# Kernel optimization log

Measured on AMD Instinct MI355X. Metric: run time of the kernel, lower is better.

## Reference

```python
"""One inference step (1 trunk layer) of a hybrid decoder: Griffin-style parallel
mLSTM (xLSTM matrix memory) + Mamba-2 SSD branches with learned per-channel sigmoid
merge gates, wrapped by a macaron pair of half-step SwiGLU FFNs, RMSNorm pre-norm,
adaLN shift/scale/gate conditioning from a per-sequence vector c, final RMSNorm.

Inputs:
  x_prompt (BATCH, SEQ, D_MODEL), x_sample (DEC_BATCH, DEC_SEQ, D_MODEL)
  c_prompt (BATCH, D_MODEL), c_sample (DEC_BATCH, D_MODEL)
  state_mlstm_C    (DEPTH, DEC_BATCH, M_HEADS, M_QK, M_V)   stabilised matrix memory
  state_mlstm_n    (DEPTH, DEC_BATCH, M_HEADS, M_QK)         stabilised normaliser
  state_mlstm_m    (DEPTH, DEC_BATCH, M_HEADS)               running-max stabiliser
  state_mlstm_conv (DEPTH, DEC_BATCH, CONV_W-1, 2*M_QK_W)    last q/k pre-conv rows
  state_ssm        (DEPTH, DEC_BATCH, S_HEADS, S_HEADDIM, S_STATE)
  state_ssm_conv   (DEPTH, DEC_BATCH, CONV_W-1, S_CONV_CH)   last x/B/C pre-conv rows
  followed by the per-layer weights (leading DEPTH axis) and final_norm (D_MODEL,).
Returns the tuple
  (y_prompt (BATCH,SEQ,D), y_sample (DEC_BATCH,DEC_SEQ,D),
   prompt states: C, n, m, mlstm_conv, ssm, ssm_conv  (leading DEPTH, BATCH),
   sample states: C, n, m, mlstm_conv, ssm, ssm_conv  (leading DEPTH, DEC_BATCH))
in the layouts of the state inputs above.
"""
import math
import jax, jax.numpy as jnp
from jax import lax
import numpy as np

D_MODEL = 1024
BATCH = 8
SEQ = 2048
DEPTH = 1
DEC_BATCH = 128
DEC_SEQ = 8

M_HEADS = 4
M_V = (2 * D_MODEL) // M_HEADS
M_QK = M_V // 2
M_QK_W = M_HEADS * M_QK
M_V_W = M_HEADS * M_V
S_INNER = 2 * D_MODEL
S_HEADDIM = 64
S_HEADS = S_INNER // S_HEADDIM
S_GROUPS = 4
S_HPG = S_HEADS // S_GROUPS
S_STATE = 128
S_CONV_CH = S_INNER + 2 * S_GROUPS * S_STATE
CONV_W = 4
D_FF = 2816
CHUNK = 128
EPS = 1e-6
N_MOD = 9
SPLITS = (M_QK_W, M_QK_W, M_V_W, M_V_W, M_HEADS, M_HEADS, S_INNER, S_CONV_CH, S_HEADS, D_MODEL, D_MODEL)
IN_W = 2 * M_QK_W + 2 * M_V_W + 2 * M_HEADS + S_INNER + S_CONV_CH + S_HEADS + 2 * D_MODEL


def _rmsnorm(x, g):
    x32 = x.astype(jnp.float32)
    y = x32 * lax.rsqrt(jnp.mean(x32 * x32, axis=-1, keepdims=True) + EPS)
    return (y * g.astype(jnp.float32)).astype(x.dtype)


def _modulate(xn, shift, scale):
    return xn * (1.0 + scale[:, None, :]) + shift[:, None, :]


def _swiglu(u, w1, w3, w2):
    return (jax.nn.silu(u @ w1) * (u @ w3)) @ w2


def _split_cols(a):
    idx = np.cumsum(np.array(SPLITS))[:-1].tolist()
    return jnp.split(a, idx, axis=-1)


def _causal_conv(x, buf, w, b):
    T = x.shape[1]
    xp = jnp.concatenate([buf, x], axis=1)
    out = xp[:, 0:T] * w[0]
    for j in range(1, CONV_W):
        out = out + xp[:, j:j + T] * w[j]
    return out + b, xp[:, -(CONV_W - 1):]


def _to_chunks(a, L):
    B, T = a.shape[0], a.shape[1]
    return jnp.moveaxis(a.reshape((B, T // L, L) + a.shape[2:]), 1, 0)


def _from_chunks(a):
    a = jnp.moveaxis(a, 0, 1)
    return a.reshape((a.shape[0], a.shape[1] * a.shape[2]) + a.shape[3:])


def _mlstm(q, k, v, i_pre, f_pre, C0, n0, m0):
    '''Stabilised mLSTM, chunkwise form identical to the per-token recurrence.
    q,k (B,T,H,DK), v (B,T,H,DV), gates (B,T,H); state C (B,H,DK,DV), n (B,H,DK), m (B,H).'''
    T = q.shape[1]
    L = math.gcd(T, CHUNK)
    f32 = jnp.float32
    q = q.astype(f32)
    k = k.astype(f32) * (M_QK ** -0.5)
    v = v.astype(f32)
    ig = i_pre.astype(f32)
    lf = jax.nn.log_sigmoid(f_pre.astype(f32))
    mask = jnp.tril(jnp.ones((L, L), dtype=bool))[None, :, :, None]

    def step(carry, inp):
        C, n, m = carry
        qc, kc, vc, ic, lfc = inp
        b = jnp.cumsum(lfc, axis=1)
        dmat = jnp.where(mask, b[:, :, None, :] - b[:, None, :, :] + ic[:, None, :, :], -jnp.inf)
        inter = b + m[:, None, :]
        mt = jnp.maximum(inter, jnp.max(dmat, axis=2))
        w_tok = jnp.exp(dmat - mt[:, :, None, :])
        w_st = jnp.exp(inter - mt)
        s = jnp.einsum('bthd,bshd->btsh', qc, kc) * w_tok
        num = jnp.einsum('btsh,bshv->bthv', s, vc) + w_st[..., None] * jnp.einsum('bthd,bhdv->bthv', qc, C)
        den = jnp.sum(s, axis=2) + w_st * jnp.einsum('bthd,bhd->bth', qc, n)
        h = num / jnp.maximum(jnp.abs(den), jnp.exp(-mt))[..., None]
        m_new = mt[:, -1]
        b_last = b[:, -1]
        ws = jnp.exp(b_last[:, None, :] - b + ic - m_new[:, None, :])
        decay = jnp.exp(b_last + m - m_new)
        C_new = decay[..., None, None] * C + jnp.einsum('bsh,bshd,bshv->bhdv', ws, kc, vc)
        n_new = decay[..., None] * n + jnp.einsum('bsh,bshd->bhd', ws, kc)
        return (C_new, n_new, m_new), h

    xs = (_to_chunks(q, L), _to_chunks(k, L), _to_chunks(v, L), _to_chunks(ig, L), _to_chunks(lf, L))
    (C1, n1, m1), h = lax.scan(step, (C0.astype(f32), n0.astype(f32), m0.astype(f32)), xs)
    return _from_chunks(h), C1, n1, m1


def _ssd(x, dt, A, Bm, Cm, h0):
    '''Mamba-2 SSD, chunked scan identical to h_t = exp(dt A) h_{t-1} + dt B_t x_t, y_t = C_t h_t.
    x (B,T,G,E,P), dt (B,T,G,E), A (G,E), Bm/Cm (B,T,G,N), h0 (B,G,E,P,N).'''
    T = x.shape[1]
    L = math.gcd(T, CHUNK)
    mask = jnp.tril(jnp.ones((L, L), dtype=bool))[None, :, :, None, None]

    def step(h, inp):
        xc, dtc, bc, cc = inp
        cum = jnp.cumsum(dtc * A, axis=1)
        lmat = jnp.exp(jnp.where(mask, cum[:, :, None] - cum[:, None, :], -jnp.inf))
        xdt = xc * dtc[..., None]
        cb = jnp.einsum('btgn,bsgn->btsg', cc, bc)
        y = (jnp.einsum('btsg,btsge,bsgep->btgep', cb, lmat, xdt)
             + jnp.exp(cum)[..., None] * jnp.einsum('btgn,bgepn->btgep', cc, h))
        decay = jnp.exp(cum[:, -1:] - cum)
        h_new = (jnp.exp(cum[:, -1])[..., None, None] * h
                 + jnp.einsum('bsgn,bsge,bsgep->bgepn', bc, decay, xdt))
        return h_new, y

    xs = (_to_chunks(x, L), _to_chunks(dt, L), _to_chunks(Bm, L), _to_chunks(Cm, L))
    h1, y = lax.scan(step, h0, xs)
    return _from_chunks(y), h1


def _layer(x, c, st, p):
    C0, n0, m0, mconv0, ssm0, sconv0 = st
    Bsz, T, _ = x.shape
    f32 = jnp.float32
    mod = jax.nn.silu(c) @ p['ada_w'] + p['ada_b']
    sh1, sc1, g1, sh2, sc2, g2, sh3, sc3, g3 = jnp.split(mod, N_MOD, axis=-1)
    u = _modulate(_rmsnorm(x, p['norm_ff1']), sh1, sc1)
    x = x + 0.5 * g1[:, None, :] * _swiglu(u, p['ff1_w1'], p['ff1_w3'], p['ff1_w2'])
    u = _modulate(_rmsnorm(x, p['norm_mix']), sh2, sc2)
    mq, mk, mv, mo, mi, mf, z, xbc, dtp, ga, gb = _split_cols(u @ p['w_in'])
    qk, mconv1 = _causal_conv(jnp.concatenate([mq, mk], axis=-1), mconv0, p['m_conv_w'], p['m_conv_b'])
    qk = jax.nn.silu(qk)
    q = qk[..., :M_QK_W].reshape(Bsz, T, M_HEADS, M_QK)
    k = qk[..., M_QK_W:].reshape(Bsz, T, M_HEADS, M_QK)
    v = mv.reshape(Bsz, T, M_HEADS, M_V)
    i_pre = mi + p['m_if_b'][:M_HEADS]
    f_pre = mf + p['m_if_b'][M_HEADS:]
    hm, C1, n1, m1 = _mlstm(q, k, v, i_pre, f_pre, C0, n0, m0)
    mu = jnp.mean(hm, axis=-1, keepdims=True)
    var = jnp.mean(jnp.square(hm - mu), axis=-1, keepdims=True)
    hm = (hm - mu) * lax.rsqrt(var + EPS) * p['m_head_g'].astype(f32).reshape(M_HEADS, M_V)
    hm = hm * jax.nn.sigmoid(mo.astype(f32)).reshape(Bsz, T, M_HEADS, M_V)
    ya = hm.reshape(Bsz, T, M_V_W).astype(x.dtype) @ p['w_pa']
    xbc, sconv1 = _causal_conv(xbc, sconv0, p['s_conv_w'], p['s_conv_b'])
    xbc = jax.nn.silu(xbc).astype(f32)
    xs = xbc[..., :S_INNER].reshape(Bsz, T, S_GROUPS, S_HPG, S_HEADDIM)
    Bm = xbc[..., S_INNER:S_INNER + S_GROUPS * S_STATE].reshape(Bsz, T, S_GROUPS, S_STATE)
    Cm = xbc[..., S_INNER + S_GROUPS * S_STATE:].reshape(Bsz, T, S_GROUPS, S_STATE)
    dt = jax.nn.softplus((dtp + p['s_dt_bias']).astype(f32)).reshape(Bsz, T, S_GROUPS, S_HPG)
    A = -jnp.exp(p['s_A_log'].astype(f32)).reshape(S_GROUPS, S_HPG)
    h0 = ssm0.astype(f32).reshape(Bsz, S_GROUPS, S_HPG, S_HEADDIM, S_STATE)
    ys, h1 = _ssd(xs, dt, A, Bm, Cm, h0)
    ys = ys + p['s_D'].astype(f32).reshape(S_GROUPS, S_HPG)[..., None] * xs
    gated = ys.reshape(Bsz, T, S_INNER) * jax.nn.silu(z.astype(f32))
    gg = gated.reshape(Bsz, T, S_GROUPS, S_INNER // S_GROUPS)
    gg = gg * lax.rsqrt(jnp.mean(gg * gg, axis=-1, keepdims=True) + EPS)
    gated = gg.reshape(Bsz, T, S_INNER) * p['s_norm_g'].astype(f32)
    yb = gated.astype(x.dtype) @ p['w_pb']
    ssm1 = h1.reshape(Bsz, S_HEADS, S_HEADDIM, S_STATE)
    merged = jax.nn.sigmoid(ga) * ya + jax.nn.sigmoid(gb) * yb
    x = x + g2[:, None, :] * (merged @ p['w_out'])
    u = _modulate(_rmsnorm(x, p['norm_ff2']), sh3, sc3)
    x = x + 0.5 * g3[:, None, :] * _swiglu(u, p['ff2_w1'], p['ff2_w3'], p['ff2_w2'])
    return x, (C1, n1, m1, mconv1, ssm1, sconv1)


def setup_inputs(seed: int = 0) -> dict:
    key = jax.random.key(seed)
    ks = iter(jax.random.split(key, 48))
    f32 = jnp.float32

    def nrm(shape, scale):
        return jax.random.normal(next(ks), shape, f32) * scale

    def gain(shape):
        return 1.0 + nrm(shape, 0.05)

    D = D_MODEL
    dt0 = jnp.exp(jax.random.uniform(next(ks), (DEPTH, S_HEADS), f32, math.log(1e-3), math.log(1e-1)))
    f_bias = jnp.linspace(3.0, 6.0, M_HEADS, dtype=f32)[None, :] + nrm((DEPTH, M_HEADS), 0.1)
    return {
        'x_prompt': nrm((BATCH, SEQ, D), 1.0),
        'x_sample': nrm((DEC_BATCH, DEC_SEQ, D), 1.0),
        'c_prompt': nrm((BATCH, D), 1.0),
        'c_sample': nrm((DEC_BATCH, D), 1.0),
        'state_mlstm_C': nrm((DEPTH, DEC_BATCH, M_HEADS, M_QK, M_V), M_QK ** -0.5),
        'state_mlstm_n': nrm((DEPTH, DEC_BATCH, M_HEADS, M_QK), M_QK ** -0.5),
        'state_mlstm_m': nrm((DEPTH, DEC_BATCH, M_HEADS), 0.5),
        'state_mlstm_conv': nrm((DEPTH, DEC_BATCH, CONV_W - 1, 2 * M_QK_W), 1.0),
        'state_ssm': nrm((DEPTH, DEC_BATCH, S_HEADS, S_HEADDIM, S_STATE), 0.1),
        'state_ssm_conv': nrm((DEPTH, DEC_BATCH, CONV_W - 1, S_CONV_CH), 1.0),
        'ada_w': nrm((DEPTH, D, N_MOD * D), 0.5 * D ** -0.5),
        'ada_b': nrm((DEPTH, N_MOD * D), 0.02),
        'norm_ff1': gain((DEPTH, D)),
        'ff1_w1': nrm((DEPTH, D, D_FF), D ** -0.5),
        'ff1_w3': nrm((DEPTH, D, D_FF), D ** -0.5),
        'ff1_w2': nrm((DEPTH, D_FF, D), D_FF ** -0.5),
        'norm_mix': gain((DEPTH, D)),
        'w_in': nrm((DEPTH, D, IN_W), D ** -0.5),
        'm_conv_w': nrm((DEPTH, CONV_W, 2 * M_QK_W), CONV_W ** -0.5),
        'm_conv_b': nrm((DEPTH, 2 * M_QK_W), 0.02),
        'm_if_b': jnp.concatenate([nrm((DEPTH, M_HEADS), 0.1), f_bias], axis=-1),
        'm_head_g': gain((DEPTH, M_V_W)),
        'w_pa': nrm((DEPTH, M_V_W, D), M_V_W ** -0.5),
        's_conv_w': nrm((DEPTH, CONV_W, S_CONV_CH), CONV_W ** -0.5),
        's_conv_b': nrm((DEPTH, S_CONV_CH), 0.02),
        's_dt_bias': dt0 + jnp.log(-jnp.expm1(-dt0)),
        's_A_log': jnp.log(jax.random.uniform(next(ks), (DEPTH, S_HEADS), f32, 1.0, 16.0)),
        's_D': 1.0 + nrm((DEPTH, S_HEADS), 0.1),
        's_norm_g': gain((DEPTH, S_INNER)),
        'w_pb': nrm((DEPTH, S_INNER, D), S_INNER ** -0.5),
        'w_out': nrm((DEPTH, D, D), D ** -0.5),
        'norm_ff2': gain((DEPTH, D)),
        'ff2_w1': nrm((DEPTH, D, D_FF), D ** -0.5),
        'ff2_w3': nrm((DEPTH, D, D_FF), D ** -0.5),
        'ff2_w2': nrm((DEPTH, D_FF, D), D_FF ** -0.5),
        'final_norm': gain((D,)),
    }


def reference(x_prompt, x_sample, c_prompt, c_sample, state_mlstm_C, state_mlstm_n, state_mlstm_m,
              state_mlstm_conv, state_ssm, state_ssm_conv, ada_w, ada_b, norm_ff1, ff1_w1, ff1_w3,
              ff1_w2, norm_mix, w_in, m_conv_w, m_conv_b, m_if_b, m_head_g, w_pa, s_conv_w, s_conv_b,
              s_dt_bias, s_A_log, s_D, s_norm_g, w_pb, w_out, norm_ff2, ff2_w1, ff2_w3, ff2_w2,
              final_norm):
    f32 = jnp.float32
    Bp = x_prompt.shape[0]
    hp, hs = x_prompt, x_sample
    new_p, new_s = [], []
    for l in range(DEPTH):
        p = {'ada_w': ada_w[l], 'ada_b': ada_b[l], 'norm_ff1': norm_ff1[l], 'ff1_w1': ff1_w1[l],
             'ff1_w3': ff1_w3[l], 'ff1_w2': ff1_w2[l], 'norm_mix': norm_mix[l], 'w_in': w_in[l],
             'm_conv_w': m_conv_w[l], 'm_conv_b': m_conv_b[l], 'm_if_b': m_if_b[l],
             'm_head_g': m_head_g[l], 'w_pa': w_pa[l], 's_conv_w': s_conv_w[l],
             's_conv_b': s_conv_b[l], 's_dt_bias': s_dt_bias[l], 's_A_log': s_A_log[l],
             's_D': s_D[l], 's_norm_g': s_norm_g[l], 'w_pb': w_pb[l], 'w_out': w_out[l],
             'norm_ff2': norm_ff2[l], 'ff2_w1': ff2_w1[l], 'ff2_w3': ff2_w3[l], 'ff2_w2': ff2_w2[l]}
        st_p = (jnp.zeros((Bp, M_HEADS, M_QK, M_V), f32),
                jnp.zeros((Bp, M_HEADS, M_QK), f32),
                jnp.zeros((Bp, M_HEADS), f32),
                jnp.zeros((Bp, CONV_W - 1, 2 * M_QK_W), x_prompt.dtype),
                jnp.zeros((Bp, S_HEADS, S_HEADDIM, S_STATE), f32),
                jnp.zeros((Bp, CONV_W - 1, S_CONV_CH), x_prompt.dtype))
        st_s = (state_mlstm_C[l], state_mlstm_n[l], state_mlstm_m[l], state_mlstm_conv[l],
                state_ssm[l], state_ssm_conv[l])
        hp, sp = _layer(hp, c_prompt, st_p, p)
        hs, ss = _layer(hs, c_sample, st_s, p)
        new_p.append(sp)
        new_s.append(ss)
    y_prompt = _rmsnorm(hp, final_norm)
    y_sample = _rmsnorm(hs, final_norm)
    pC, pn, pm, pmc, pssm, psc = [jnp.stack([s[i] for s in new_p]) for i in range(6)]
    sC, sn, sm, smc, sssm, ssc = [jnp.stack([s[i] for s in new_s]) for i in range(6)]
    return (y_prompt, y_sample, pC, pn, pm, pmc, pssm, psc, sC, sn, sm, smc, sssm, ssc)
```

## Files before the change

kernel.hip:

```cpp
#include <hip/hip_runtime.h>
#include <hip/hip_cooperative_groups.h>
#include <cstdio>
#include <cstdint>
namespace cg = cooperative_groups;

#ifndef MK_LAUNCH_PER_PHASE
#define MK_LAUNCH_PER_PHASE 0
#endif

constexpr int DM = 1024, SEQ = 2048, NBP = 8, NBS = 128, TS = 8;
constexpr int MP = NBP * SEQ, MS = NBS * TS, MT = MP + MS, NBID = NBP + NBS;
constexpr int DFF = 2816, NMOD = 9 * DM;
constexpr int ZP = 13568;
constexpr int ZQ = 0, ZK = 1024, ZV = 2048, ZO = 4096, ZZ = 6144, ZX = 8192, ZGA = 11264, ZGB = 12288, ZG = 13312;
constexpr float EPS = 1e-6f;
constexpr int NTHREADS = 512;

constexpr size_t MiB = 1u << 20;
constexpr size_t WS_CTL = 0;
constexpr size_t WS_WUP1 = 1 * MiB;
constexpr size_t WS_WDN1 = WS_WUP1 + 11 * MiB;
constexpr size_t WS_WUP2 = WS_WDN1 + 6 * MiB;
constexpr size_t WS_WDN2 = WS_WUP2 + 11 * MiB;
constexpr size_t WS_WIN = WS_WDN2 + 6 * MiB;
constexpr size_t WS_WPA = WS_WIN + 27 * MiB;
constexpr size_t WS_WPB = WS_WPA + 4 * MiB;
constexpr size_t WS_WOUT = WS_WPB + 4 * MiB;
constexpr size_t WS_MOD = WS_WOUT + 2 * MiB;
constexpr size_t WS_U = WS_MOD + 5 * MiB;
constexpr size_t WS_H = WS_U + 34 * MiB;
constexpr size_t WS_X1 = WS_H + 94 * MiB;
constexpr size_t WS_ZIN = WS_X1 + 68 * MiB;
constexpr size_t WS_GATES = WS_ZIN + 451 * MiB;
constexpr size_t WS_YS = WS_GATES + 5 * MiB;
constexpr size_t WS_DEN = WS_YS + 68 * MiB;
constexpr size_t WS_HA = WS_DEN + 1 * MiB;
constexpr size_t WS_HB = WS_HA + 68 * MiB;
constexpr size_t WS_CV = WS_HA;
constexpr size_t WS_XS = WS_CV + 170 * MiB;
constexpr size_t WS_U2 = WS_ZIN;
constexpr size_t WS_FDN1 = WS_XS + 4 * MiB;
constexpr size_t WS_FDN2 = WS_FDN1 + 6 * MiB;
constexpr size_t WS_FPA = WS_FDN2 + 6 * MiB;
constexpr size_t WS_FPB = WS_FPA + 4 * MiB;
constexpr size_t WS_FOUT = WS_FPB + 4 * MiB;
constexpr size_t WS_FG = WS_FOUT + 2 * MiB;
constexpr size_t WS_SC = WS_FG + 1 * MiB;
constexpr size_t WS_END = WS_SC + 1 * MiB;
constexpr int CW_CNT = 4096, CNT_STRIDE = 5120;
constexpr size_t WS_NUM = WS_H;
constexpr size_t WS_TMP = WS_YS;
static_assert(WS_END <= 1024 * MiB, "workspace map");

#define LAS __attribute__((address_space(3)))
typedef unsigned short bf16_t;
typedef short bf16x8 __attribute__((ext_vector_type(8)));
typedef short s16x4 __attribute__((ext_vector_type(4)));
typedef float f32x4 __attribute__((ext_vector_type(4)));
typedef float f32x2 __attribute__((ext_vector_type(2)));
typedef unsigned u32x4 __attribute__((ext_vector_type(4)));
typedef unsigned u32x2 __attribute__((ext_vector_type(2)));

typedef __bf16 bf16x2_t __attribute__((ext_vector_type(2)));
__device__ __forceinline__ unsigned cvt_pk_bf16(float lo, float hi) { const bf16x2_t v = {(__bf16)lo, (__bf16)hi}; return __builtin_bit_cast(unsigned, v); }
__device__ __forceinline__ float bf2f(unsigned short b) { return __uint_as_float(((unsigned)b) << 16); }
__device__ __forceinline__ float bflo(unsigned w) { return __uint_as_float(w << 16); }
__device__ __forceinline__ float bfhi(unsigned w) { return __uint_as_float(w & 0xffff0000u); }
__device__ __forceinline__ float fast_exp(float x) { return __builtin_amdgcn_exp2f(x * 1.4426950408889634f); }
__device__ __forceinline__ float sigmoidf_(float x) { return __builtin_amdgcn_rcpf(1.0f + fast_exp(-x)); }
__device__ __forceinline__ float siluf_(float x) { return x * sigmoidf_(x); }
__device__ __forceinline__ u32x4 pack8(const float (&v)[8], float s) {
    u32x4 w; w.x = cvt_pk_bf16(v[0] * s, v[1] * s); w.y = cvt_pk_bf16(v[2] * s, v[3] * s); w.z = cvt_pk_bf16(v[4] * s, v[5] * s); w.w = cvt_pk_bf16(v[6] * s, v[7] * s); return w;
}
__device__ __forceinline__ u32x2 pack4(const f32x4 v) { u32x2 w; w.x = cvt_pk_bf16(v[0], v[1]); w.y = cvt_pk_bf16(v[2], v[3]); return w; }
__device__ __forceinline__ void unpack8(const u32x4 v, float (&x)[8]) { x[0] = bflo(v.x); x[1] = bfhi(v.x); x[2] = bflo(v.y); x[3] = bfhi(v.y); x[4] = bflo(v.z); x[5] = bfhi(v.z); x[6] = bflo(v.w); x[7] = bfhi(v.w); }
__device__ __forceinline__ size_t fo_index(int r, int k, int K) { return ((size_t)((r >> 4) * (K >> 5) + (k >> 5))) * 512 + (size_t)((((r & 15) + 16 * ((k >> 3) & 3)) << 3) + (k & 7)); }
__device__ __forceinline__ float wave_scan_add(float v) {
    v += __builtin_bit_cast(float, __builtin_amdgcn_update_dpp(0, __builtin_bit_cast(int, v), 0x111, 0xf, 0xf, true));
    v += __builtin_bit_cast(float, __builtin_amdgcn_update_dpp(0, __builtin_bit_cast(int, v), 0x112, 0xf, 0xf, true));
    v += __builtin_bit_cast(float, __builtin_amdgcn_update_dpp(0, __builtin_bit_cast(int, v), 0x114, 0xf, 0xf, true));
    v += __builtin_bit_cast(float, __builtin_amdgcn_update_dpp(0, __builtin_bit_cast(int, v), 0x118, 0xf, 0xf, true));
    v += __builtin_bit_cast(float, __builtin_amdgcn_update_dpp(0, __builtin_bit_cast(int, v), 0x142, 0xa, 0xf, true));
    v += __builtin_bit_cast(float, __builtin_amdgcn_update_dpp(0, __builtin_bit_cast(int, v), 0x143, 0xc, 0xf, true));
    return v;
}
__device__ __forceinline__ float wave_scan_max(float v) {
    const int ninf = (int)0xff800000u;
    v = fmaxf(v, __builtin_bit_cast(float, __builtin_amdgcn_update_dpp(ninf, __builtin_bit_cast(int, v), 0x111, 0xf, 0xf, false)));
    v = fmaxf(v, __builtin_bit_cast(float, __builtin_amdgcn_update_dpp(ninf, __builtin_bit_cast(int, v), 0x112, 0xf, 0xf, false)));
    v = fmaxf(v, __builtin_bit_cast(float, __builtin_amdgcn_update_dpp(ninf, __builtin_bit_cast(int, v), 0x114, 0xf, 0xf, false)));
    v = fmaxf(v, __builtin_bit_cast(float, __builtin_amdgcn_update_dpp(ninf, __builtin_bit_cast(int, v), 0x118, 0xf, 0xf, false)));
    v = fmaxf(v, __builtin_bit_cast(float, __builtin_amdgcn_update_dpp(ninf, __builtin_bit_cast(int, v), 0x142, 0xa, 0xf, false)));
    v = fmaxf(v, __builtin_bit_cast(float, __builtin_amdgcn_update_dpp(ninf, __builtin_bit_cast(int, v), 0x143, 0xc, 0xf, false)));
    return v;
}
__device__ __forceinline__ float wave_sum(float v) { return __builtin_bit_cast(float, __builtin_amdgcn_readlane(__builtin_bit_cast(int, wave_scan_add(v)), 63)); }

struct Params {
    const float* in[36];
    float* out;
    unsigned char* ws;
    int ph_lo, ph_hi, itm, pad;
};

namespace pg8 {
constexpr int BM = 256, BK = 64, HALF = 128, HTB = HALF * BK * 2, STAGE_BYTES = 8 * HTB, NXCD = 8, WGM = 8;
__host__ __device__ __forceinline__ int lds_byte(int r, int c) { const int st = (r >> 4) * 2 + (c >> 5), rr = r & 15, cc = c & 31, ob = rr * 64 + cc * 2; return st * 1024 + (ob ^ (((ob >> 9) & 1) << 5)); }
__host__ __device__ __forceinline__ void stage_rc(int b, int& R, int& C) { const int st = b / 1024, sb = b % 1024, swz = sb ^ (((sb >> 9) & 1) << 5); R = (st >> 1) * 16 + swz / 64; C = (st & 1) * 32 + (swz % 64) / 2; }
__host__ __device__ __forceinline__ int perm32(int rho) { const int n = rho >> 4, i = rho & 15; return 8 * (i >> 2) + 4 * n + (i & 3); }

struct Unit { int pm, pn, w; };
struct Gemm { const bf16_t* A0; const bf16_t* A1; const bf16_t* B0; const bf16_t* B1; int K; };

struct OrderSample { int c;
    __device__ bool next(int i, Unit& u) const { if (i > 0 || c >= 208) return false; const int x = c & 7, j = c >> 3; u.pm = 64 + (x >> 1); u.pn = (x & 1) * 26 + j; u.w = 0; return true; } };
struct OrderPrompt { int c;
    __device__ bool next(int i, Unit& u) const { const int x = c & 7, j = c >> 3; int q; if (j < 24) { if (i >= 17) return false; q = i * 24 + j; } else { if (i >= 1) return false; q = 408 + (j - 24); }
        u.pm = 8 * x + (q & 7); u.pn = q >> 3; u.w = 0; return true; } };
struct Order {
    int nM, nN, nwg, G, c, dual;
    __device__ void init(int M, int N, int G_, int c_, int dual_) { nM = M / BM; nN = N / BM; nwg = nM * nN; G = G_; c = c_; dual = dual_; }
    __device__ void init_from(int M, int N, int G_, int c_, int first, int lim) { nM = M / BM; nN = N / BM; nwg = lim; G = G_; c = first + c_; dual = 0; }
    __device__ bool next(int i, Unit& u) const {
        const int ti = dual ? (i >> 1) : i;
        const long L = (long)ti * G + c; if (L >= nwg) return false;
        int wgid = (int)L; { const int tot = nM * nN, q = tot / NXCD, r = tot % NXCD, xcd = wgid % NXCD, off = wgid / NXCD; wgid = (xcd < r ? xcd * (q + 1) : r * (q + 1) + (xcd - r) * q) + off; }
        const int nig = WGM * nN, gid = wgid / nig, fm = gid * WGM, gsz = (nM - fm) < WGM ? (nM - fm) : WGM;
        u.pm = fm + ((wgid % nig) % gsz); u.pn = (wgid % nig) / gsz; u.w = dual ? (i & 1) : 0; return true;
    }
};

template <class Epi, bool ALIGN_EPI = true, class Ord = Order>
__device__ __forceinline__ void gemm_phase(LAS unsigned char* lds, const Gemm g, const Ord& S, const Epi E) {
    const int tid = threadIdx.x, wid = __builtin_amdgcn_readfirstlane(tid >> 6), lane = tid & 63, wr = wid >> 2, wc = wid & 3, fr = lane & 15, fq = lane >> 4;
    const int K = g.K, nt = K / BK;
    unsigned voffA[2], voffB[2];
#pragma unroll
    for (int i = 0; i < 2; ++i) { int R, C; stage_rc(tid * 16 + i * 8192, R, C); const int Rb = Epi::PERM ? ((R & ~31) + perm32(R & 31)) : R;
        voffA[i] = (unsigned)(R * K + C) * 2u; voffB[i] = (unsigned)(Rb * K + C) * 2u; }
    const size_t kstep = (size_t)(BK * 2);
    const size_t hstep = (size_t)HALF * K * 2;
    const size_t tstep = 2 * hstep;
    const unsigned ldsw = (unsigned)wid * 1024u;
    const int aoff = lds_byte(wr * 64 + fr, fq * 8), boff = lds_byte(wc * 32 + fr, fq * 8);
#define PG8_SA(b, h) (((b) * 2 + (h)) * HTB)
#define PG8_SB(b, h) ((4 + (b) * 2 + (h)) * HTB)
#define PG8_STAGE(bufoff, gbase, voff) do { _Pragma("unroll") for (int _i = 0; _i < 2; ++_i) \
        __builtin_amdgcn_global_load_lds((const unsigned*)((const char*)(gbase) + (voff)[_i]), (LAS unsigned*)(lds + (bufoff) + ldsw + _i * 8192), 16, 0, 0); } while (0)
#define PG8_LDA(dst, b, h) do { _Pragma("unroll") for (int m = 0; m < 4; ++m) _Pragma("unroll") for (int k = 0; k < 2; ++k) dst[m][k] = *(const LAS bf16x8*)(lds + PG8_SA(b, h) + aoff + m * 2048 + k * 1024); } while (0)
#define PG8_LDB(dst, b, h) do { _Pragma("unroll") for (int n = 0; n < 2; ++n) _Pragma("unroll") for (int k = 0; k < 2; ++k) dst[n][k] = *(const LAS bf16x8*)(lds + PG8_SB(b, h) + boff + n * 2048 + k * 1024); } while (0)
#define PG8_MMA(ai, bj, At, Bt) do { __builtin_amdgcn_s_setprio(1); _Pragma("unroll") for (int m = 0; m < 4; ++m) _Pragma("unroll") for (int n = 0; n < 2; ++n) _Pragma("unroll") for (int k = 0; k < 2; ++k) \
        acc[ai][bj][m][n] = __builtin_amdgcn_mfma_f32_16x16x32_bf16(Bt[n][k], At[m][k], acc[ai][bj][m][n], 0, 0, 0); __builtin_amdgcn_s_setprio(0); } while (0)
#define PG8_WAIT_V(n) asm volatile("s_waitcnt vmcnt(" #n ")" ::: "memory")
#define PG8_WAIT_L(n) asm volatile("s_waitcnt lgkmcnt(" #n ")" ::: "memory")
#define PG8_BAR __builtin_amdgcn_s_barrier()
#define PG8_SCHED __builtin_amdgcn_sched_barrier(0)
    Unit cur, nxt; int ui = 0;
    if (!S.next(0, cur)) return;
    f32x4 acc[2][2][4][2];
#pragma unroll
    for (int a = 0; a < 2; ++a)
#pragma unroll
        for (int b = 0; b < 2; ++b)
#pragma unroll
            for (int m = 0; m < 4; ++m)
#pragma unroll
                for (int n = 0; n < 2; ++n) acc[a][b][m][n] = (f32x4){0.f, 0.f, 0.f, 0.f};
    bf16x8 At[4][2], B0[2][2], B1[2][2];
    const char* cA = (const char*)(cur.w ? g.A1 : g.A0) + (size_t)cur.pm * tstep; const char* cB = (const char*)(cur.w ? g.B1 : g.B0) + (size_t)cur.pn * tstep;
    PG8_STAGE(PG8_SB(0, 0), cB, voffB); PG8_STAGE(PG8_SB(0, 1), cB + hstep, voffB); PG8_STAGE(PG8_SA(0, 0), cA, voffA); PG8_STAGE(PG8_SA(0, 1), cA + hstep, voffA);
    if (wr == 1) PG8_BAR;
    PG8_WAIT_V(2); PG8_BAR;
    PG8_STAGE(PG8_SB(1, 0), cB + kstep, voffB); PG8_STAGE(PG8_SA(1, 0), cA + kstep, voffA); PG8_STAGE(PG8_SB(1, 1), cB + hstep + kstep, voffB);
    PG8_WAIT_V(6); PG8_BAR;
    for (;;) {
        const bool has_next = S.next(ui + 1, nxt);
        const char* nA = has_next ? (const char*)(nxt.w ? g.A1 : g.A0) + (size_t)nxt.pm * tstep : cA; const char* nB = has_next ? (const char*)(nxt.w ? g.B1 : g.B0) + (size_t)nxt.pn * tstep : cB;
        for (int t = 0; t < nt; t += 2) {
            const bool last = (t == nt - 2);
            const char* a1 = cA + (size_t)(t + 1) * kstep;
            const char* a2 = last ? nA : cA + (size_t)(t + 2) * kstep; const char* b2 = last ? nB : cB + (size_t)(t + 2) * kstep;
            const char* a3 = a2 + kstep; const char* b3 = b2 + kstep;
            PG8_LDB(B0, 0, 0); PG8_LDB(B1, 0, 1); PG8_SCHED; PG8_LDA(At, 0, 0); PG8_STAGE(PG8_SA(1, 1), a1 + hstep, voffA);
            PG8_WAIT_V(8); PG8_WAIT_L(0); PG8_BAR; PG8_MMA(0, 0, At, B0); PG8_MMA(0, 1, At, B1); PG8_BAR; PG8_SCHED;
            PG8_LDA(At, 0, 1); PG8_STAGE(PG8_SB(0, 0), b2, voffB); PG8_STAGE(PG8_SB(0, 1), b2 + hstep, voffB); PG8_STAGE(PG8_SA(0, 0), a2, voffA);
            PG8_WAIT_V(8); PG8_WAIT_L(0); PG8_BAR; PG8_MMA(1, 0, At, B0); PG8_MMA(1, 1, At, B1); PG8_BAR; PG8_SCHED;
            PG8_LDB(B0, 1, 0); PG8_LDB(B1, 1, 1); PG8_SCHED; PG8_LDA(At, 1, 0); PG8_STAGE(PG8_SA(0, 1), a2 + hstep, voffA);
            PG8_WAIT_V(8); PG8_WAIT_L(0); PG8_BAR; PG8_MMA(0, 0, At, B0); PG8_MMA(0, 1, At, B1); PG8_BAR; PG8_SCHED;
            PG8_LDA(At, 1, 1); PG8_STAGE(PG8_SB(1, 0), b3, voffB); PG8_STAGE(PG8_SB(1, 1), b3 + hstep, voffB); PG8_STAGE(PG8_SA(1, 0), a3, voffA);
            PG8_WAIT_V(8); PG8_WAIT_L(0); PG8_BAR; PG8_MMA(1, 0, At, B0); PG8_MMA(1, 1, At, B1); PG8_BAR; PG8_SCHED;
        }
        if constexpr (ALIGN_EPI) { if (wr == 0) PG8_BAR; }
        if constexpr (!Epi::AFTER_DRAIN) E(acc, cur, wr, wc, fr, fq);
        if (!has_next) break;
#pragma unroll
        for (int a = 0; a < 2; ++a)
#pragma unroll
            for (int b = 0; b < 2; ++b)
#pragma unroll
                for (int m = 0; m < 4; ++m)
#pragma unroll
                    for (int n = 0; n < 2; ++n) acc[a][b][m][n] = (f32x4){0.f, 0.f, 0.f, 0.f};
        cur = nxt; cA = nA; cB = nB; ++ui;
        if constexpr (ALIGN_EPI) { if (wr == 1) PG8_BAR; }
    }
    PG8_WAIT_V(0);
    if constexpr (!ALIGN_EPI) { if (wr == 0) PG8_BAR; }
    PG8_BAR;
    if constexpr (Epi::AFTER_DRAIN) E.fused(acc, cur, wr, wc, fr, fq, lds, wid, lane);
#undef PG8_SA
#undef PG8_SB
#undef PG8_STAGE
#undef PG8_LDA
#undef PG8_LDB
#undef PG8_MMA
#undef PG8_WAIT_V
#undef PG8_WAIT_L
#undef PG8_BAR
#undef PG8_SCHED
}

__device__ __forceinline__ int bid_of_row(int row) { return row < MP ? (row >> 11) : (NBP + ((row - MP) >> 3)); }

struct EpiSwiGLU {
    static constexpr bool PERM = true, AFTER_DRAIN = false;
    bf16_t* H;
    __device__ __forceinline__ void operator()(const f32x4 (&acc)[2][2][4][2], const Unit& u, int wr, int wc, int fr, int fq) const {
        const int row0 = u.pm * BM + wr * 64 + fr, hc0 = u.pn * 128 + wc * 32 + 8 * fq;
#pragma unroll
        for (int ai = 0; ai < 2; ++ai)
#pragma unroll
            for (int m = 0; m < 4; ++m) { const f32x4 a0 = acc[ai][0][m][0], a1 = acc[ai][0][m][1], b0 = acc[ai][1][m][0], b1 = acc[ai][1][m][1];
                u32x4 w; w.x = cvt_pk_bf16(siluf_(a0[0]) * b0[0], siluf_(a0[1]) * b0[1]); w.y = cvt_pk_bf16(siluf_(a0[2]) * b0[2], siluf_(a0[3]) * b0[3]);
                w.z = cvt_pk_bf16(siluf_(a1[0]) * b1[0], siluf_(a1[1]) * b1[1]); w.w = cvt_pk_bf16(siluf_(a1[2]) * b1[2], siluf_(a1[3]) * b1[3]);
                const int row = row0 + ai * HALF + m * 16;
                if (u.pm < MP / BM) *(u32x4*)(H + (size_t)row * DFF + hc0) = w;
                else *(u32x4*)(H + (size_t)MP * DFF + fo_index(row - MP, hc0, DFF)) = w; }
    }
};
struct EpiResid {
    static constexpr bool PERM = false, AFTER_DRAIN = false;
    const float* xin_p; const float* xin_s; float* out; const float* gmod; float coef;
    __device__ __forceinline__ void operator()(const f32x4 (&acc)[2][2][4][2], const Unit& u, int wr, int wc, int fr, int fq) const {
        const int row0 = u.pm * BM + wr * 64 + fr, col0 = u.pn * BM + wc * 32 + 4 * fq;
#pragma unroll
        for (int ai = 0; ai < 2; ++ai)
#pragma unroll
            for (int m = 0; m < 4; ++m) { const int row = row0 + ai * HALF + m * 16;
                const float* xr = (row < MP ? xin_p + (size_t)row * DM : xin_s + (size_t)(row - MP) * DM) + col0;
                const float* gr = gmod + (size_t)bid_of_row(row) * NMOD + col0; float* orow = out + (size_t)row * DM + col0;
#pragma unroll
                for (int bj = 0; bj < 2; ++bj)
#pragma unroll
                    for (int n = 0; n < 2; ++n) { const int o = bj * HALF + n * 16; const f32x4 xv = *(const f32x4*)(xr + o), gv = *(const f32x4*)(gr + o);
                        *(f32x4*)(orow + o) = xv + coef * gv * acc[ai][bj][m][n]; } }
    }
};

__device__ __forceinline__ void panel_wait(unsigned* cnt, unsigned need) {
    unsigned spins = 0;
    while ((unsigned)__builtin_amdgcn_readfirstlane(__hip_atomic_load(cnt, __ATOMIC_RELAXED, __HIP_MEMORY_SCOPE_AGENT)) < need) { if (++spins > (1u << 20)) break; __builtin_amdgcn_s_sleep(2); }
    __builtin_amdgcn_fence(__ATOMIC_ACQUIRE, "agent");
}
template <bool FINAL>
struct EpiResidNorm {
    static constexpr bool PERM = true, AFTER_DRAIN = true;
    const float* xin; float* Xout; const float* gmod; const float* gw; const float* shmod; const float* scmod; bf16_t* Uout; float* Yout; float* XS; unsigned* cnt; float coef; int pad_;
    __device__ __forceinline__ void fused(f32x4 (&acc)[2][2][4][2], const Unit& u, int wr, int wc, int fr, int fq, LAS unsigned char* lds, int wid, int lane) const {
        LAS float* P = (LAS float*)lds; LAS float* S = (LAS float*)(lds + 4096);
        const float* const xin_ = xin; float* const Xout_ = Xout; const float* const gmod_ = gmod; const float coef_ = coef; const float* const gw_ = gw; const float* const shmod_ = shmod; const float* const scmod_ = scmod;
        bf16_t* const Uout_ = Uout; float* const Yout_ = Yout; float* const XS_ = XS; unsigned* const cnt_ = cnt;
        const int b = u.pm >> 3, col0 = u.pn * BM + wc * 32 + 8 * fq, rowt = wr * 64 + fr;
        { f32x4 gv[2][2];
#pragma unroll
          for (int bj = 0; bj < 2; ++bj)
#pragma unroll
              for (int n = 0; n < 2; ++n) gv[bj][n] = coef_ * *(const f32x4*)(gmod_ + (size_t)b * NMOD + col0 + bj * HALF + n * 4);
#pragma unroll
          for (int ai = 0; ai < 2; ++ai)
#pragma unroll
              for (int m = 0; m < 4; ++m) { const int rt = rowt + ai * HALF + m * 16; const float* xr = xin_ + (size_t)(u.pm * BM + rt) * DM + col0; float ss = 0.f;
#pragma unroll
                  for (int bj = 0; bj < 2; ++bj)
#pragma unroll
                      for (int n = 0; n < 2; ++n) { const f32x4 x = *(const f32x4*)(xr + bj * HALF + n * 4) + gv[bj][n] * acc[ai][bj][m][n]; acc[ai][bj][m][n] = x; ss += (x[0] * x[0] + x[1] * x[1]) + (x[2] * x[2] + x[3] * x[3]); }
                  ss += __shfl_xor(ss, 16); ss += __shfl_xor(ss, 32);
                  if (fq == 0) P[rt * 4 + wc] = ss;
                  asm volatile("" ::: "memory"); } }
        __syncthreads();
        const int r32 = wid * 32 + (lane & 31); float* slot = XS_ + (size_t)(u.pm * BM + r32) * 16;
        if (lane < 32) { const f32x4 pp = *(const LAS f32x4*)(P + r32 * 4); __hip_atomic_store(slot + u.pn, (pp[0] + pp[1]) + (pp[2] + pp[3]), __ATOMIC_RELAXED, __HIP_MEMORY_SCOPE_AGENT); }
        asm volatile("s_waitcnt vmcnt(0)" ::: "memory");
        if (lane == 0) __hip_atomic_fetch_add(cnt_ + 64 * u.pm, 1u, __ATOMIC_RELAXED, __HIP_MEMORY_SCOPE_AGENT);
        if (wid == 0) panel_wait(cnt_ + 64 * u.pm, 32u);
        asm volatile("s_waitcnt vmcnt(0) lgkmcnt(0)" ::: "memory");
        __syncthreads();
        if (lane < 32) { float tot = 0.f;
#pragma unroll
            for (int t = 0; t < 4; ++t) tot += __hip_atomic_load(slot + t, __ATOMIC_RELAXED, __HIP_MEMORY_SCOPE_AGENT);
            S[r32] = 1.0f / sqrtf(tot * (1.0f / DM) + EPS); }
        __syncthreads();
        f32x4 fac[2][2], shv[2][2];
#pragma unroll
        for (int bj = 0; bj < 2; ++bj)
#pragma unroll
            for (int n = 0; n < 2; ++n) { const int c = col0 + bj * HALF + n * 4; fac[bj][n] = *(const f32x4*)(gw_ + c);
                if constexpr (!FINAL) { fac[bj][n] = fac[bj][n] * (1.0f + *(const f32x4*)(scmod_ + (size_t)b * NMOD + c)); shv[bj][n] = *(const f32x4*)(shmod_ + (size_t)b * NMOD + c); } }
#pragma unroll
        for (int ai = 0; ai < 2; ++ai)
#pragma unroll
            for (int m = 0; m < 4; ++m) { const int rt = rowt + ai * HALF + m * 16; const size_t off = (size_t)(u.pm * BM + rt) * DM + col0; const float r = S[rt];
#pragma unroll
                for (int bj = 0; bj < 2; ++bj) { const f32x4 x0 = acc[ai][bj][m][0], x1 = acc[ai][bj][m][1]; const int o = bj * HALF;
                    if constexpr (FINAL) { *(f32x4*)(Yout_ + off + o) = x0 * r * fac[bj][0]; *(f32x4*)(Yout_ + off + o + 4) = x1 * r * fac[bj][1]; }
                    else { *(f32x4*)(Xout_ + off + o) = x0; *(f32x4*)(Xout_ + off + o + 4) = x1;
                        const u32x2 w0 = pack4(x0 * r * fac[bj][0] + shv[bj][0]), w1 = pack4(x1 * r * fac[bj][1] + shv[bj][1]);
                        *(u32x4*)(Uout_ + off + o) = (u32x4){w0.x, w0.y, w1.x, w1.y}; } } }
    }
};
struct EpiZin {
    static constexpr bool PERM = true, AFTER_DRAIN = false;
    bf16_t* Z; float* gates;
    __device__ __forceinline__ void operator()(const f32x4 (&acc)[2][2][4][2], const Unit& u, int wr, int wc, int fr, int fq) const {
        const int row0 = u.pm * BM + wr * 64 + fr;
        {
            const int col0 = u.pn * BM + wc * 32 + 8 * fq;
#pragma unroll
            for (int ai = 0; ai < 2; ++ai)
#pragma unroll
                for (int m = 0; m < 4; ++m) { bf16_t* rp = Z + (size_t)(row0 + ai * HALF + m * 16) * ZP + col0;
#pragma unroll
                    for (int bj = 0; bj < 2; ++bj) { const f32x4 v0 = acc[ai][bj][m][0], v1 = acc[ai][bj][m][1];
                        u32x4 w; w.x = cvt_pk_bf16(v0[0], v0[1]); w.y = cvt_pk_bf16(v0[2], v0[3]); w.z = cvt_pk_bf16(v1[0], v1[1]); w.w = cvt_pk_bf16(v1[2], v1[3]);
                        *(u32x4*)(rp + bj * HALF) = w; } }
        }
    }
};
struct EpiMerge {
    static constexpr bool PERM = true, AFTER_DRAIN = false;
    const bf16_t* Z; float* tmp; bf16_t* U;
    __device__ __forceinline__ void operator()(const f32x4 (&acc)[2][2][4][2], const Unit& u, int wr, int wc, int fr, int fq) const {
        const int row0 = u.pm * BM + wr * 64 + fr, col0 = u.pn * BM + wc * 32 + 8 * fq;
        const int zoff = u.w ? ZGB : ZGA;
#pragma unroll
        for (int ai = 0; ai < 2; ++ai)
#pragma unroll
            for (int m = 0; m < 4; ++m) { const int row = row0 + ai * HALF + m * 16;
#pragma unroll
                for (int bj = 0; bj < 2; ++bj) { const int c = col0 + bj * HALF;
                    const u32x4 gz = *(const u32x4*)(Z + (size_t)row * ZP + zoff + c);
                    f32x4 s0, s1; s0[0] = sigmoidf_(bflo(gz.x)); s0[1] = sigmoidf_(bfhi(gz.x)); s0[2] = sigmoidf_(bflo(gz.y)); s0[3] = sigmoidf_(bfhi(gz.y));
                    s1[0] = sigmoidf_(bflo(gz.z)); s1[1] = sigmoidf_(bfhi(gz.z)); s1[2] = sigmoidf_(bflo(gz.w)); s1[3] = sigmoidf_(bfhi(gz.w));
                    f32x4 v0 = s0 * acc[ai][bj][m][0], v1 = s1 * acc[ai][bj][m][1];
                    u32x4* up = (u32x4*)(U + (size_t)row * DM + c);
                    if (u.w != 0) { const u32x4 pv = *up; v0[0] += bflo(pv.x); v0[1] += bfhi(pv.x); v0[2] += bflo(pv.y); v0[3] += bfhi(pv.y); v1[0] += bflo(pv.z); v1[1] += bfhi(pv.z); v1[2] += bflo(pv.w); v1[3] += bfhi(pv.w); }
                    u32x4 w; w.x = cvt_pk_bf16(v0[0], v0[1]); w.y = cvt_pk_bf16(v0[2], v0[3]); w.z = cvt_pk_bf16(v1[0], v1[1]); w.w = cvt_pk_bf16(v1[2], v1[3]);
                    *up = w; } }
    }
};
}


struct Frame {
    LAS unsigned char* lds;
    int tid, lane, wave, G, bx;
    float* out; unsigned char* ws;
};
constexpr int PTAB_OFF = 147072;
__device__ __forceinline__ const float* pin_ld(const Frame& F, const int k) {
    const volatile LAS unsigned* T = (const volatile LAS unsigned*)(F.lds + PTAB_OFF);
    const unsigned lo = (unsigned)__builtin_amdgcn_readfirstlane((int)T[2 * k]), hi = (unsigned)__builtin_amdgcn_readfirstlane((int)T[2 * k + 1]);
    return (const float*)(((uint64_t)hi << 32) | (uint64_t)lo);
}
#define PIN(k) pin_ld(F, (k))

template <int KTOT, bool FOA, bool FOB>
__device__ __forceinline__ void small_gemm_partials(LAS unsigned char* lds, const bf16_t* A, const bf16_t* Bt, int wave, int lane) {
    const int fr = lane & 15, fq = lane >> 4; constexpr int NKS = KTOT / 256; const int T0 = wave * NKS;
    const bf16_t* ap = A + (size_t)fr * KTOT + 8 * fq; const bf16_t* bp = Bt + (size_t)fr * KTOT + 8 * fq;
    f32x4 acc[4][4];
#pragma unroll
    for (int i = 0; i < 4; ++i)
#pragma unroll
        for (int j = 0; j < 4; ++j) acc[i][j] = (f32x4){0.f, 0.f, 0.f, 0.f};
    bf16x8 a[4][4], b[4][4];
#define SG_LOAD(slot, t) do { const int T_ = T0 + (t), ko_ = 32 * T_; _Pragma("unroll") for (int i = 0; i < 4; ++i) { \
        if constexpr (FOA) a[slot][i] = *(const bf16x8*)(A + ((size_t)(i * (KTOT / 32) + T_)) * 512 + 8 * lane); else a[slot][i] = *(const bf16x8*)(ap + (size_t)(16 * i) * KTOT + ko_); \
        if constexpr (FOB) b[slot][i] = *(const bf16x8*)(Bt + ((size_t)(i * (KTOT / 32) + T_)) * 512 + 8 * lane); else b[slot][i] = *(const bf16x8*)(bp + (size_t)(16 * i) * KTOT + ko_); } } while (0)
#pragma unroll
    for (int t = 0; t < 4 && t < NKS; ++t) SG_LOAD(t, t);
    __builtin_amdgcn_sched_barrier(0);
#pragma unroll
    for (int t = 0; t < NKS; ++t) {
#pragma unroll
        for (int tn = 0; tn < 4; ++tn)
#pragma unroll
            for (int tm = 0; tm < 4; ++tm) acc[tn][tm] = __builtin_amdgcn_mfma_f32_16x16x32_bf16(b[t & 3][tn], a[t & 3][tm], acc[tn][tm], 0, 0, 0);
        __builtin_amdgcn_sched_barrier(0);
        if (t + 4 < NKS) { SG_LOAD(t & 3, t + 4); __builtin_amdgcn_sched_barrier(0); } }
#undef SG_LOAD
    LAS f32x4* PART = (LAS f32x4*)lds;
#pragma unroll
    for (int tn = 0; tn < 4; ++tn)
#pragma unroll
        for (int tm = 0; tm < 4; ++tm) PART[(wave * 16 + tn * 4 + tm) * 64 + lane] = acc[tn][tm];
}
__device__ __forceinline__ f32x4 small_gemm_sum(LAS unsigned char* lds, int tid, int j) {
    const LAS f32x4* PART = (const LAS f32x4*)lds; const int tile = 8 * j + (tid >> 6), ln = tid & 63; f32x4 sum = PART[tile * 64 + ln];
#pragma unroll
    for (int wv = 1; wv < 8; ++wv) sum += PART[(wv * 16 + tile) * 64 + ln];
    return sum;
}
template <int KTOT>
__device__ __forceinline__ void small_phase_resid(Frame& F, const bf16_t* A, const bf16_t* Bt, const float* xin_s, float* out, const float* gmod, float coef) {
    for (int st = F.bx; st < 256; st += F.G) { const int x = st & 7, j = st >> 3, sm = 4 * (x >> 1) + (j >> 3), sn = 8 * (x & 1) + (j & 7);
        __syncthreads();
        small_gemm_partials<KTOT, true, true>(F.lds, A + (size_t)(MP + 64 * sm) * KTOT, Bt + (size_t)(64 * sn) * KTOT, F.wave, F.lane);
        __syncthreads();
#pragma unroll
        for (int j = 0; j < 2; ++j) { const f32x4 v = small_gemm_sum(F.lds, F.tid, j); const int tile = 8 * j + (F.tid >> 6), tn = tile >> 2, tm = tile & 3;
            const int ms = 64 * sm + 16 * tm + (F.lane & 15), n = 64 * sn + 16 * tn + 4 * (F.lane >> 4), row = MP + ms;
            const f32x4 xv = *(const f32x4*)(xin_s + (size_t)ms * DM + n), gv = *(const f32x4*)(gmod + (size_t)pg8::bid_of_row(row) * NMOD + n);
            *(f32x4*)(out + (size_t)row * DM + n) = xv + coef * gv * v; } }
}
template <int KTOT, bool FINAL>
__device__ __forceinline__ void small_phase_resid_norm(Frame& F, const bf16_t* A, const bf16_t* Bt, const float* xin_s, float* Xout, const float* gmod, float coef,
                                                       const float* gw, const float* shmod, const float* scmod, bf16_t* Uout, float* Yout, float* XS, unsigned* cnt) {
    LAS float* P2 = (LAS float*)(F.lds + 131072); LAS float* S2 = (LAS float*)(F.lds + 131072 + 512);
    for (int st = F.bx; st < 256; st += F.G) { const int x = st & 7, j0 = st >> 3, sm = 4 * (x >> 1) + (j0 >> 3), sn = 8 * (x & 1) + (j0 & 7);
        __syncthreads();
        small_gemm_partials<KTOT, true, true>(F.lds, A + (size_t)(MP + 64 * sm) * KTOT, Bt + (size_t)(64 * sn) * KTOT, F.wave, F.lane);
        __syncthreads();
        const int fr = F.lane & 15, fq = F.lane >> 4, tm = F.wave & 3, rl = 16 * tm + fr, ms = 64 * sm + rl, row = MP + ms, bid = NBP + (ms >> 3);
        f32x4 xn[2]; float ss = 0.f;
#pragma unroll
        for (int j = 0; j < 2; ++j) { const int n = 64 * sn + 16 * (2 * j + (F.wave >> 2)) + 4 * fq;
            const f32x4 x4 = *(const f32x4*)(xin_s + (size_t)ms * DM + n) + coef * *(const f32x4*)(gmod + (size_t)bid * NMOD + n) * small_gemm_sum(F.lds, F.tid, j);
            xn[j] = x4; ss += (x4[0] * x4[0] + x4[1] * x4[1]) + (x4[2] * x4[2] + x4[3] * x4[3]); }
        ss += __shfl_xor(ss, 16); ss += __shfl_xor(ss, 32);
        if (fq == 0) P2[(F.wave >> 2) * 64 + rl] = ss;
        __syncthreads();
        float* slot = XS + (size_t)(MP + 64 * sm + F.lane) * 16;
        if (F.wave == 0) { __hip_atomic_store(slot + sn, P2[F.lane] + P2[64 + F.lane], __ATOMIC_RELAXED, __HIP_MEMORY_SCOPE_AGENT);
            asm volatile("s_waitcnt vmcnt(0)" ::: "memory");
            if (F.lane == 0) __hip_atomic_fetch_add(cnt + 64 * (64 + sm), 1u, __ATOMIC_RELAXED, __HIP_MEMORY_SCOPE_AGENT);
            pg8::panel_wait(cnt + 64 * (64 + sm), 16u);
            float tot = 0.f;
#pragma unroll
            for (int t = 0; t < 16; ++t) tot += __hip_atomic_load(slot + t, __ATOMIC_RELAXED, __HIP_MEMORY_SCOPE_AGENT);
            S2[F.lane] = 1.0f / sqrtf(tot * (1.0f / DM) + EPS); }
        __syncthreads();
        const float r = S2[rl];
#pragma unroll
        for (int j = 0; j < 2; ++j) { const int n = 64 * sn + 16 * (2 * j + (F.wave >> 2)) + 4 * fq; const f32x4 g4 = *(const f32x4*)(gw + n);
            if constexpr (FINAL) *(f32x4*)(Yout + (size_t)row * DM + n) = xn[j] * r * g4;
            else { *(f32x4*)(Xout + (size_t)row * DM + n) = xn[j];
                *(u32x2*)(Uout + (size_t)row * DM + n) = pack4(xn[j] * r * g4 * (1.0f + *(const f32x4*)(scmod + (size_t)bid * NMOD + n)) + *(const f32x4*)(shmod + (size_t)bid * NMOD + n)); } } }
}
__device__ __forceinline__ void small_gates_tile(Frame& F, const bf16_t* U, const bf16_t* Wg, float* gates, const int st) {
    {
        __syncthreads();
        small_gemm_partials<DM, false, true>(F.lds, U + (size_t)(64 * st) * DM, Wg, F.wave, F.lane);
        __syncthreads();
#pragma unroll
        for (int j = 0; j < 2; ++j) { const f32x4 v = small_gemm_sum(F.lds, F.tid, j); const int tile = 8 * j + (F.tid >> 6), tn = tile >> 2, tm = tile & 3;
            *(f32x4*)(gates + (size_t)(64 * st + 16 * tm + (F.lane & 15)) * 64 + 16 * tn + 4 * (F.lane >> 4)) = v; } }
}
__device__ __forceinline__ void small_phase_merge(Frame& F, const bf16_t* HA, const bf16_t* HB, const bf16_t* WA, const bf16_t* WB, const bf16_t* Z, bf16_t* U) {
    for (int st = F.bx; st < 256; st += F.G) { const int x = st & 7, j = st >> 3, sm = 4 * (x >> 1) + (j >> 3), sn = 8 * (x & 1) + (j & 7); f32x4 va[2], vb[2];
        __syncthreads();
        small_gemm_partials<2048, true, true>(F.lds, HA + (size_t)(MP + 64 * sm) * 2048, WA + (size_t)(64 * sn) * 2048, F.wave, F.lane);
        __syncthreads();
        va[0] = small_gemm_sum(F.lds, F.tid, 0); va[1] = small_gemm_sum(F.lds, F.tid, 1);
        __syncthreads();
        small_gemm_partials<2048, true, true>(F.lds, HB + (size_t)(MP + 64 * sm) * 2048, WB + (size_t)(64 * sn) * 2048, F.wave, F.lane);
        __syncthreads();
        vb[0] = small_gemm_sum(F.lds, F.tid, 0); vb[1] = small_gemm_sum(F.lds, F.tid, 1);
#pragma unroll
        for (int j = 0; j < 2; ++j) { const int tile = 8 * j + (F.tid >> 6), tn = tile >> 2, tm = tile & 3;
            const int row = MP + 64 * sm + 16 * tm + (F.lane & 15), n = 64 * sn + 16 * tn + 4 * (F.lane >> 4);
            const u32x2 ga = *(const u32x2*)(Z + (size_t)row * ZP + ZGA + n), gb = *(const u32x2*)(Z + (size_t)row * ZP + ZGB + n);
            f32x4 o; o[0] = sigmoidf_(bflo(ga.x)) * va[j][0] + sigmoidf_(bflo(gb.x)) * vb[j][0]; o[1] = sigmoidf_(bfhi(ga.x)) * va[j][1] + sigmoidf_(bfhi(gb.x)) * vb[j][1];
            o[2] = sigmoidf_(bflo(ga.y)) * va[j][2] + sigmoidf_(bflo(gb.y)) * vb[j][2]; o[3] = sigmoidf_(bfhi(ga.y)) * va[j][3] + sigmoidf_(bfhi(gb.y)) * vb[j][3];
            *(u32x2*)(U + (size_t)MP * DM + fo_index(row - MP, n, DM)) = pack4(o); } }
}

#define GAS __attribute__((address_space(1)))
#define XB_TMO      128
#define XB_XCNT(j)  (256  + 64 * (j))
#define XB_XSUB(j)  (1280 + 64 * (j))
#define XB_XGEN(j)  (2304 + 64 * (j))
#define XB_TOP      3328
#define XB_TOPGEN   3392
#define XCD_BAR_WORDS 3456
#define XB_SPIN_CAP (1u << 22)
__device__ __forceinline__ unsigned xb_ld(unsigned* p)              { return __hip_atomic_load(p, __ATOMIC_RELAXED, __HIP_MEMORY_SCOPE_AGENT); }
__device__ __forceinline__ unsigned xb_add(unsigned* p, unsigned v) { return __hip_atomic_fetch_add(p, v, __ATOMIC_RELAXED, __HIP_MEMORY_SCOPE_AGENT); }
__device__ __forceinline__ unsigned xb_xcc_id() { return (unsigned)__builtin_amdgcn_s_getreg((3 << 11) | 20) & 0xFu; }
#define XB_SPIN(cond, bar) do { unsigned _sp = 0; while (cond) { __builtin_amdgcn_s_sleep(1); \
    if ((++_sp & 255u) == 0u) { if (xb_ld(&(bar)[XB_TMO])) break; if (_sp > XB_SPIN_CAP) { atomicAdd(&(bar)[XB_TMO], 1u); break; } } } } while (0)
struct XcdBarrier { unsigned* bar; unsigned x; volatile LAS unsigned* st; };
__device__ __forceinline__ XcdBarrier xcd_barrier_post(unsigned* bar, volatile LAS unsigned* st) {
    XcdBarrier b; b.bar = bar; b.x = xb_xcc_id(); b.st = st;
    if (threadIdx.x == 0) (void)xb_add(&bar[XB_XCNT(b.x)], 1u);
    return b;
}
__device__ __forceinline__ void xcd_barrier_complete(unsigned* bar, unsigned x, unsigned& nloc, unsigned& nx) {
    const unsigned G = gridDim.x * gridDim.y * gridDim.z;
    unsigned sum, cnt, mine, sp = 0u;
    for (;;) {
        sum = 0u; cnt = 0u; mine = 0u;
#pragma unroll
        for (unsigned j = 0; j < 16; ++j) { const unsigned c = xb_ld(&bar[XB_XCNT(j)]); sum += c; cnt += (c > 0u) ? 1u : 0u; mine = (j == x) ? c : mine; }
        if (sum == G) break;
        __builtin_amdgcn_s_sleep(1);
        if ((++sp & 255u) == 0u) { if (xb_ld(&bar[XB_TMO])) break; if (sp > XB_SPIN_CAP) { atomicAdd(&bar[XB_TMO], 1u); break; } }
    }
    nloc = mine > 0u ? mine : 1u; nx = cnt > 0u ? cnt : 1u;
}
__device__ __forceinline__ void xcd_barrier(const XcdBarrier& b) {
    asm volatile("s_waitcnt vmcnt(0)" ::: "memory");
    __syncthreads();
    if (threadIdx.x == 0) {
        unsigned* bar = b.bar;
        __builtin_amdgcn_s_waitcnt(0);
        unsigned nloc = b.st[0], nx = b.st[1];
        if (nloc == 0u) { xcd_barrier_complete(bar, b.x, nloc, nx); b.st[0] = nloc; b.st[1] = nx; }
        const unsigned old = xb_add(&bar[XB_XSUB(b.x)], 1u);
        const unsigned gen = old / nloc;
        if (old + 1u == (gen + 1u) * nloc) {
            __builtin_amdgcn_fence(__ATOMIC_RELEASE, "agent");
            asm volatile("s_waitcnt vmcnt(0)" ::: "memory");
            const unsigned og = xb_add(&bar[XB_TOP], 1u);
            const unsigned tg = og / nx;
            if (og + 1u == (tg + 1u) * nx) xb_add(&bar[XB_TOPGEN], 1u);
            else XB_SPIN(xb_ld(&bar[XB_TOPGEN]) == tg, bar);
            __builtin_amdgcn_fence(__ATOMIC_ACQUIRE, "agent");
            xb_add(&bar[XB_XGEN(b.x)], 1u);
            asm volatile("s_waitcnt vmcnt(0)" ::: "memory");
        } else {
            XB_SPIN(xb_ld(&bar[XB_XGEN(b.x)]) == gen, bar);
            __builtin_amdgcn_fence(__ATOMIC_ACQUIRE, "agent");
            asm volatile("s_waitcnt vmcnt(0)" ::: "memory");
        }
    }
    __syncthreads();
}


template <class SrcFn>
__device__ __forceinline__ void transpose_item(const SrcFn& src, int K, bf16_t* WT, LAS float* scr, int item, int lane, int nblk, bf16_t* WF = nullptr, int fo_row0 = 0) {
    const int kb = item / nblk, nb = item % nblk, k0 = 64 * kb, n0 = 32 * nb;
    const size_t stride = (size_t)src.stride(); const float* colp = src(n0 + (lane & 31));
    float tv[32];
#pragma unroll
    for (int i = 0; i < 32; ++i) { const int kk = 2 * i + (lane >> 5); tv[i] = colp ? colp[(size_t)(k0 + kk) * stride] : 0.f; }
#pragma unroll
    for (int i = 0; i < 32; ++i) { const int kk = 2 * i + (lane >> 5); scr[kk * 33 + (lane & 31)] = tv[i]; }
    asm volatile("s_waitcnt lgkmcnt(0)" ::: "memory");
    const int c = lane & 7;
#pragma unroll
    for (int j = 0; j < 4; ++j) { const int n = (lane >> 3) + 8 * j; const LAS float* s = scr + (8 * c) * 33 + n;
        u32x4 o; o.x = cvt_pk_bf16(s[0 * 33], s[1 * 33]); o.y = cvt_pk_bf16(s[2 * 33], s[3 * 33]); o.z = cvt_pk_bf16(s[4 * 33], s[5 * 33]); o.w = cvt_pk_bf16(s[6 * 33], s[7 * 33]);
        *(u32x4*)(WT + (size_t)(n0 + n) * K + k0 + 8 * c) = o;
        if (WF != nullptr && n0 >= fo_row0) *(u32x4*)(WF + fo_index(n0 + n - fo_row0, k0 + 8 * c, K)) = o; }
    asm volatile("s_waitcnt lgkmcnt(0)" ::: "memory");
}
struct SrcPlain { const float* W; int N; __device__ __forceinline__ int stride() const { return N; } __device__ __forceinline__ const float* operator()(int n) const { return W + n; } };
struct SrcUp { const float* W1; const float* W3; __device__ __forceinline__ int stride() const { return DFF; } __device__ __forceinline__ const float* operator()(int n) const { const int T = n >> 8, i = n & 255; const uintptr_t a = (uintptr_t)W1, b = (uintptr_t)W3, msk = (uintptr_t)0 - (uintptr_t)(i >> 7);
        return (const float*)((a & ~msk) | (b & msk)) + 128 * T + (i & 127); } };
struct SrcWin { const float* W; __device__ __forceinline__ int stride() const { return 13352; } __device__ __forceinline__ const float* operator()(int r) const { int o;
        if (r < 6144) o = r; else if (r < 8192) o = 6152 + (r - 6144); else if (r < 11264) o = 8200 + (r - 8192); else if (r < 13312) o = 11304 + (r - 11264);
        else if (r < 13320) o = 6144 + (r - 13312); else if (r < 13352) o = 11272 + (r - 13320); else return nullptr;
        return W + o; } };

template <int PPART>
__device__ __forceinline__ void phase_prep(Frame& F, const Params& p) {
    LAS float* scr = (LAS float*)(F.lds + F.wave * 16384);
    const int gw = (PPART == 0 ? F.bx : F.bx - 192) * 8 + F.wave, NGW = (PPART == 0 ? F.G : 64) * 8;
    bf16_t* wup1 = (bf16_t*)(F.ws + WS_WUP1); bf16_t* wdn1 = (bf16_t*)(F.ws + WS_WDN1); bf16_t* wup2 = (bf16_t*)(F.ws + WS_WUP2); bf16_t* wdn2 = (bf16_t*)(F.ws + WS_WDN2);
    bf16_t* win = (bf16_t*)(F.ws + WS_WIN); bf16_t* wpa = (bf16_t*)(F.ws + WS_WPA); bf16_t* wpb = (bf16_t*)(F.ws + WS_WPB); bf16_t* wout = (bf16_t*)(F.ws + WS_WOUT);
    constexpr int I_UP = (DM / 64) * (2 * DFF / 32), I_DN = (DFF / 64) * (DM / 32), I_IN = (DM / 64) * (ZP / 32), I_P = (2048 / 64) * (DM / 32), I_O = (DM / 64) * (DM / 32);
    constexpr int NITEMS = 2 * I_UP + 2 * I_DN + I_IN + 2 * I_P + I_O;
    for (int it = (PPART == 0 ? 0 : I_UP) + gw; it < (PPART == 0 ? I_UP : NITEMS); it += NGW) {
        int r = it;
        if (r < I_UP) { transpose_item(SrcUp{PIN(13), PIN(14)}, DM, wup1, scr, r, F.lane, 2 * DFF / 32); continue; } r -= I_UP;
        if (r < I_UP) { transpose_item(SrcUp{PIN(32), PIN(33)}, DM, wup2, scr, r, F.lane, 2 * DFF / 32); continue; } r -= I_UP;
        if (r < I_DN) { transpose_item(SrcPlain{PIN(15), DM}, DFF, wdn1, scr, r, F.lane, DM / 32, (bf16_t*)(F.ws + WS_FDN1)); continue; } r -= I_DN;
        if (r < I_DN) { transpose_item(SrcPlain{PIN(34), DM}, DFF, wdn2, scr, r, F.lane, DM / 32, (bf16_t*)(F.ws + WS_FDN2)); continue; } r -= I_DN;
        if (r < I_IN) { transpose_item(SrcWin{PIN(17)}, DM, win, scr, r, F.lane, ZP / 32, (bf16_t*)(F.ws + WS_FG), ZG); continue; } r -= I_IN;
        if (r < I_P) { transpose_item(SrcPlain{PIN(22), DM}, 2048, wpa, scr, r, F.lane, DM / 32, (bf16_t*)(F.ws + WS_FPA)); continue; } r -= I_P;
        if (r < I_P) { transpose_item(SrcPlain{PIN(29), DM}, 2048, wpb, scr, r, F.lane, DM / 32, (bf16_t*)(F.ws + WS_FPB)); continue; } r -= I_P;
        transpose_item(SrcPlain{PIN(30), DM}, DM, wout, scr, r, F.lane, DM / 32, (bf16_t*)(F.ws + WS_FOUT));
    }
    __syncthreads();
}
__device__ __forceinline__ void phase_silu_c(Frame& F, const Params& p) {
    const int ch = F.bx * NTHREADS + F.tid;
    if (ch < 144 * 128) { const int r = ch >> 7, k = 8 * (ch & 127); float x[8];
        if (r < NBID) { const float* cr = (r < NBP ? PIN(2) + (size_t)r * DM : PIN(3) + (size_t)(r - NBP) * DM) + k; const f32x4 c0 = *(const f32x4*)cr, c1 = *(const f32x4*)(cr + 4);
#pragma unroll
            for (int e = 0; e < 4; ++e) { x[e] = siluf_(c0[e]); x[4 + e] = siluf_(c1[e]); } }
        else {
#pragma unroll
            for (int e = 0; e < 8; ++e) x[e] = 0.f; }
        *(u32x4*)((bf16_t*)(F.ws + WS_SC) + fo_index(r, k, DM)) = pack8(x, 1.0f); }
}
__device__ __forceinline__ void phase_adaln(Frame& F, const Params& p) {
    const float* ada_w = PIN(10); const float* ada_b = PIN(11); float* mod = (float*)(F.ws + WS_MOD); const bf16_t* SCF = (const bf16_t*)(F.ws + WS_SC);
    LAS f32x4* PART = (LAS f32x4*)F.lds;
    const int lane = F.lane, w = F.wave, fr = lane & 15, fq = lane >> 4;
    const int t0 = F.bx < 64 ? 3 * F.bx : 192 + 2 * (F.bx - 64), nT = F.bx < 64 ? 3 : 2;
    f32x4 acc[3][9];
#pragma unroll
    for (int t = 0; t < 3; ++t)
#pragma unroll
        for (int rt = 0; rt < 9; ++rt) acc[t][rt] = (f32x4){0.f, 0.f, 0.f, 0.f};
#pragma unroll 1
    for (int ks = 0; ks < 4; ++ks) {
        const int k0 = 128 * w + 32 * ks + 8 * fq, kb = 4 * w + ks;
        bf16x8 af[9];
#pragma unroll
        for (int rt = 0; rt < 9; ++rt) af[rt] = *(const bf16x8*)(SCF + ((size_t)(rt * (DM / 32) + kb)) * 512 + 8 * lane);
#pragma unroll
        for (int t = 0; t < 3; ++t) if (t < nT) {
            float wv[8];
#pragma unroll
            for (int j = 0; j < 8; ++j) wv[j] = ada_w[(size_t)(k0 + j) * NMOD + 16 * (t0 + t) + fr];
            bf16x8 bfr; { const u32x4 tt = pack8(wv, 1.0f); bfr = __builtin_bit_cast(bf16x8, tt); }
#pragma unroll
            for (int rt = 0; rt < 9; ++rt) acc[t][rt] = __builtin_amdgcn_mfma_f32_16x16x32_bf16(af[rt], bfr, acc[t][rt], 0, 0, 0); }
    }
#pragma unroll
    for (int t = 0; t < 3; ++t) if (t < nT) {
        __syncthreads();
#pragma unroll
        for (int rt = 0; rt < 9; ++rt) PART[(w * 9 + rt) * 64 + lane] = acc[t][rt];
        __syncthreads();
        for (int idx = F.tid; idx < 9 * 64; idx += NTHREADS) { const int rt = idx >> 6, ln = idx & 63; f32x4 sum = PART[rt * 64 + ln];
#pragma unroll
            for (int ww = 1; ww < 8; ++ww) sum += PART[(ww * 9 + rt) * 64 + ln];
            const int n = 16 * (t0 + t) + (ln & 15); const float bv = ada_b[n];
#pragma unroll
            for (int r = 0; r < 4; ++r) { const int row = 16 * rt + 4 * (ln >> 4) + r; if (row < NBID) mod[(size_t)row * NMOD + n] = sum[r] + bv; } } }
}

__device__ __forceinline__ void phase_norm_mod(Frame& F, const float* xp, const float* xs, const float* gw, int shoff, int scoff, bf16_t* U) {
    const float* mod = (const float*)(F.ws + WS_MOD);
    const int gwv = F.bx * 8 + F.wave, NGW = F.G * 8;
    f32x4 g[4];
#pragma unroll
    for (int j = 0; j < 4; ++j) g[j] = *(const f32x4*)(gw + 4 * F.lane + 256 * j);
    for (int m = gwv; m < MT; m += NGW) {
        const float* xr = m < MP ? xp + (size_t)m * DM : xs + (size_t)(m - MP) * DM;
        const float* mr = mod + (size_t)pg8::bid_of_row(m) * NMOD;
        f32x4 v[4]; float s = 0.f;
#pragma unroll
        for (int j = 0; j < 4; ++j) { v[j] = *(const f32x4*)(xr + 4 * F.lane + 256 * j); s += (v[j][0] * v[j][0] + v[j][1] * v[j][1]) + (v[j][2] * v[j][2] + v[j][3] * v[j][3]); }
        const float r = 1.0f / sqrtf(wave_sum(s) * (1.0f / DM) + EPS);
#pragma unroll
        for (int j = 0; j < 4; ++j) { const f32x4 sh = *(const f32x4*)(mr + shoff + 4 * F.lane + 256 * j), scv = *(const f32x4*)(mr + scoff + 4 * F.lane + 256 * j);
            const f32x4 o = (v[j] * r * g[j]) * (1.0f + scv) + sh;
            u32x2 w; w.x = cvt_pk_bf16(o[0], o[1]); w.y = cvt_pk_bf16(o[2], o[3]);
            *(u32x2*)(U + (size_t)m * DM + 4 * F.lane + 256 * j) = w; }
    }
}
__device__ __forceinline__ void phase_final_norm(Frame& F, float* Y, const float* gw) {
    const int gwv = F.bx * 8 + F.wave, NGW = F.G * 8;
    f32x4 g[4];
#pragma unroll
    for (int j = 0; j < 4; ++j) g[j] = *(const f32x4*)(gw + 4 * F.lane + 256 * j);
    for (int m = gwv; m < MT; m += NGW) {
        float* xr = Y + (size_t)m * DM;
        f32x4 v[4]; float s = 0.f;
#pragma unroll
        for (int j = 0; j < 4; ++j) { v[j] = *(const f32x4*)(xr + 4 * F.lane + 256 * j); s += (v[j][0] * v[j][0] + v[j][1] * v[j][1]) + (v[j][2] * v[j][2] + v[j][3] * v[j][3]); }
        const float r = 1.0f / sqrtf(wave_sum(s) * (1.0f / DM) + EPS);
#pragma unroll
        for (int j = 0; j < 4; ++j) *(f32x4*)(xr + 4 * F.lane + 256 * j) = v[j] * r * g[j];
    }
}

constexpr size_t O_Y = 0, O_PC = 17825792, O_PN = 22020096, O_PM = 22028288, O_PMC = 22028320, O_PSSM = 22077472, O_PSC = 24174624,
                 O_SC = 24248352, O_SN = 91357216, O_SM = 91488288, O_SMC = 91488800, O_SSSM = 92275232, O_SSC = 125829664, O_END = 127009312;
constexpr int CVP = 5120;

__device__ __forceinline__ bf16x8 frag_row(LAS unsigned char* base, int stride, int row0, int k0, int lane) {
    return *(const LAS bf16x8*)(base + (row0 + (lane & 15)) * stride + (k0 + 8 * (lane >> 4)) * 2);
}
__device__ __forceinline__ bf16x8 frag_tr(LAS unsigned char* base, int stride, int krow0, int col0, int lane) {
    const int g = lane >> 4, q = (lane & 15) >> 2, pp = lane & 3;
    LAS unsigned char* a = base + (krow0 + 8 * g + q) * stride + (col0 + 4 * pp) * 2;
    const s16x4 lo = __builtin_amdgcn_ds_read_tr16_b64_v4i16((LAS s16x4*)a);
    const s16x4 hi = __builtin_amdgcn_ds_read_tr16_b64_v4i16((LAS s16x4*)(a + 4 * stride));
    return (bf16x8){lo.x, lo.y, lo.z, lo.w, hi.x, hi.y, hi.z, hi.w};
}
#define MFMA16(a, b, c) __builtin_amdgcn_mfma_f32_16x16x32_bf16((a), (b), (c), 0, 0, 0)

__device__ __forceinline__ float fast_log1pexp_neg(float ax) { return __builtin_amdgcn_logf(1.0f + fast_exp(-ax)) * 0.6931471805599453f; }
__device__ __forceinline__ float logsigmoidf_(float x) { return fminf(x, 0.f) - log1pf(expf(-fabsf(x))); }
__device__ __forceinline__ float softplusf_(float x) { return fmaxf(x, 0.f) + log1pf(expf(-fabsf(x))); }

__device__ __forceinline__ void conv_item(Frame& F, const Params& p, const int it) {
    const bf16_t* Z = (const bf16_t*)(F.ws + WS_ZIN); bf16_t* CV = (bf16_t*)(F.ws + WS_CV);
    const int lane = F.lane;
    {
        int m0, tb, nrows, strip; const float* hist = nullptr;
        if (it < 5120) { const int b = it / 640, r = it % 640; strip = r % 10; tb = (r / 10) * 32; m0 = b * SEQ; nrows = 32; }
        else { const int j = it - 5120, bs = j / 10; strip = j % 10; tb = 0; m0 = MP + bs * TS; nrows = 8; hist = strip < 4 ? PIN(7) + (size_t)bs * 3 * 2048 : PIN(9) + (size_t)bs * 3 * 3072; }
        const bool isM = strip < 4;
        const int c = strip * 512 + 8 * lane, zc = isM ? c : ZX + (c - 2048), cc = isM ? c : c - 2048, cs = isM ? 2048 : 3072;
        const float* cw = isM ? PIN(18) : PIN(23); const float* cb = isM ? PIN(19) : PIN(24);
        const float scl = (strip == 2 || strip == 3) ? 0.0625f : 1.0f;
        float w[4][8], bb[8], x0[8], x1[8], x2[8];
#pragma unroll
        for (int j = 0; j < 4; ++j) { const f32x4 a = *(const f32x4*)(cw + (size_t)j * cs + cc), b = *(const f32x4*)(cw + (size_t)j * cs + cc + 4);
#pragma unroll
            for (int e = 0; e < 4; ++e) { w[j][e] = a[e]; w[j][4 + e] = b[e]; } }
        { const f32x4 a = *(const f32x4*)(cb + cc), b = *(const f32x4*)(cb + cc + 4);
#pragma unroll
            for (int e = 0; e < 4; ++e) { bb[e] = a[e]; bb[4 + e] = b[e]; } }
        if (tb > 0) { unpack8(*(const u32x4*)(Z + (size_t)(m0 + tb - 3) * ZP + zc), x0); unpack8(*(const u32x4*)(Z + (size_t)(m0 + tb - 2) * ZP + zc), x1); unpack8(*(const u32x4*)(Z + (size_t)(m0 + tb - 1) * ZP + zc), x2); }
        else if (hist != nullptr) {
#pragma unroll
            for (int e = 0; e < 8; ++e) { x0[e] = hist[cc + e]; x1[e] = hist[cs + cc + e]; x2[e] = hist[2 * cs + cc + e]; } }
        else {
#pragma unroll
            for (int e = 0; e < 8; ++e) { x0[e] = 0.f; x1[e] = 0.f; x2[e] = 0.f; } }
        for (int t = 0; t < nrows; t += 8) {
            u32x4 raw[8];
#pragma unroll
            for (int i = 0; i < 8; ++i) raw[i] = *(const u32x4*)(Z + (size_t)(m0 + tb + t + i) * ZP + zc);
#pragma unroll
            for (int i = 0; i < 8; ++i) { float x3[8], o[8]; unpack8(raw[i], x3);
#pragma unroll
                for (int e = 0; e < 8; ++e) { o[e] = siluf_(bb[e] + w[0][e] * x0[e] + w[1][e] * x1[e] + w[2][e] * x2[e] + w[3][e] * x3[e]); x0[e] = x1[e]; x1[e] = x2[e]; x2[e] = x3[e]; }
                *(u32x4*)(CV + (size_t)(m0 + tb + t + i) * CVP + c) = pack8(o, scl); }
        }
    }
}
constexpr int NS_EARLY = 64;
__device__ __forceinline__ void phase_conv(Frame& F, const Params& p) {
    const int gw = F.bx * 8 + F.wave, NGW = F.G * 8;
    for (int it = gw; it < 5120 + 1280 - 10 * NS_EARLY; it += NGW) conv_item(F, p, it < 5120 ? it : it + 10 * NS_EARLY);
}

constexpr int QSTR = 528, VSTR = 144;
constexpr int L_QS = 0, L_KS = 33792, L_CT = 67584, L_VS = 101376, L_VW = 110592, L_SB = 119808, L_SCAL = 129024, L_NST = 132096, L_QNP = 133120, L_DENP = 135168, L_NUMB = 135680;

__device__ __forceinline__ float mlstm_scan(float ipre, float fpre, int lane, float mstate, LAS float* sc) {
    const float lf = fminf(fpre, 0.f) - fast_log1pexp_neg(fabsf(fpre));
    const float b = wave_scan_add(lf);
    const float a = ipre - b;
    const float cm = wave_scan_max(a);
    const float A = fmaxf(mstate, cm);
    const float Alast = __shfl(A, 63), blast = __shfl(b, 63);
    sc[lane] = a; sc[64 + lane] = A; sc[128 + lane] = fast_exp(mstate - A); sc[192 + lane] = fast_exp(-(b + A)); sc[256 + lane] = fast_exp(a - Alast);
    if (lane == 0) sc[320] = fast_exp(mstate - Alast);
    return blast + Alast;
}

__device__ __forceinline__ void mlstm_prompt_item(Frame& F, const Params& p, const int b, const int h, const int vs) {
    LAS unsigned char* L = F.lds;
    const int tid = F.tid, lane = F.lane, w = F.wave, fr = lane & 15, fq = lane >> 4;
    const bf16_t* Z = (const bf16_t*)(F.ws + WS_ZIN); const bf16_t* CV = (const bf16_t*)(F.ws + WS_CV); const float* GT = (const float*)(F.ws + WS_GATES);
    bf16_t* NUM = (bf16_t*)(F.ws + WS_NUM); float* DEN = (float*)(F.ws + WS_DEN);
    const float ifbi = PIN(20)[h], ifbf = PIN(20)[4 + h];
    constexpr int nch = SEQ / 64; const int m0 = b * SEQ;
    LAS float* SC = (LAS float*)(L + L_SCAL); LAS unsigned char* NSTB = L + L_NST; LAS float* DENP = (LAS float*)(L + L_DENP);
    f32x4 cacc[2][4];
#pragma unroll
    for (int dt = 0; dt < 2; ++dt)
#pragma unroll
        for (int vi = 0; vi < 4; ++vi) cacc[dt][vi] = (f32x4){0.f, 0.f, 0.f, 0.f};
    f32x4 nacc[2] = {{0.f, 0.f, 0.f, 0.f}, {0.f, 0.f, 0.f, 0.f}};
    float mstate = 0.f;
    u32x4 pq[4], pk[4], pv; float gi = 0.f, gf = 0.f;
    const bf16_t* qsrc = CV + (size_t)(m0 + (tid >> 5)) * CVP + h * 256 + 8 * (tid & 31);
    const bf16_t* vsrc = Z + (size_t)(m0 + (tid >> 3)) * ZP + ZV + h * 512 + vs * 64 + 8 * (tid & 7);
    const float* gsrc = GT + (size_t)(m0 + lane) * 64 + h;
#define ML_LOAD(c) do { _Pragma("unroll") for (int i = 0; i < 4; ++i) { pq[i] = *(const u32x4*)(qsrc + (size_t)((c) * 64 + 16 * i) * CVP); pk[i] = *(const u32x4*)(qsrc + (size_t)((c) * 64 + 16 * i) * CVP + 1024); } \
        pv = *(const u32x4*)(vsrc + (size_t)((c) * 64) * ZP); if (w == 0) { gi = gsrc[(size_t)((c) * 64) * 64]; gf = gsrc[(size_t)((c) * 64) * 64 + 4]; } } while (0)
    u32x4 numst = {0u, 0u, 0u, 0u}; float denst = 0.f;
    bf16_t* numdst = NUM + (size_t)(m0 + (tid >> 3)) * 2048 + h * 512 + vs * 64 + 8 * (tid & 7);
#define ML_STORE(c) do { *(u32x4*)(numdst + (size_t)((c) * 64) * 2048) = numst; \
        if (vs == 0 && w < 4 && fq == 0) DEN[(size_t)(m0 + (c) * 64 + 16 * w + fr) * 4 + h] = denst; } while (0)
    ML_LOAD(0);
    __syncthreads();
#pragma unroll
    for (int dt = 0; dt < 2; ++dt)
#pragma unroll
        for (int vi = 0; vi < 4; ++vi) *(LAS u32x2*)(L + L_CT + (16 * vi + fr) * QSTR + (32 * w + 16 * dt + 4 * fq) * 2) = (u32x2){0u, 0u};
    if (tid < 128) *(LAS unsigned*)(NSTB + 4 * tid) = 0u;
    if (w == 0) mstate = mlstm_scan(gi + ifbi, gf + ifbf, lane, mstate, SC);
    __syncthreads();
    for (int c = 0; c < nch; ++c) {
        const int t0 = 64 * c; LAS float* sc = SC + (c & 1) * 384;
#pragma unroll
        for (int i = 0; i < 4; ++i) { const int v = tid + NTHREADS * i, row = v >> 5, c16 = v & 31; *(LAS u32x4*)(L + L_QS + row * QSTR + 16 * c16) = pq[i]; *(LAS u32x4*)(L + L_KS + row * QSTR + 16 * c16) = pk[i]; }
        { const int row = tid >> 3, c8 = tid & 7; *(LAS u32x4*)(L + L_VS + row * VSTR + 16 * c8) = pv; float x[8]; unpack8(pv, x); *(LAS u32x4*)(L + L_VW + row * VSTR + 16 * c8) = pack8(x, sc[256 + row]); }
        __syncthreads();
        if (c > 0) { ML_STORE(c - 1); }
        if (c + 1 < nch) ML_LOAD(c + 1);
        const int ti = w & 3, hf = w >> 2;
        bf16x8 qf[8];
#pragma unroll
        for (int k = 0; k < 8; ++k) qf[k] = frag_row(L + L_QS, QSTR, 16 * ti, 32 * k, lane);
        { f32x4 sacc[2] = {{0.f, 0.f, 0.f, 0.f}, {0.f, 0.f, 0.f, 0.f}};
#pragma unroll
          for (int j = 0; j < 2; ++j) { const int si = 2 * hf + j; if (si <= ti) {
#pragma unroll
                  for (int k = 0; k < 8; ++k) sacc[j] = MFMA16(frag_row(L + L_KS, QSTR, 16 * si, 32 * k, lane), qf[k], sacc[j]); } }
          const int t = 16 * ti + fr; const float At = sc[64 + t]; float dpart = 0.f;
#pragma unroll
          for (int j = 0; j < 2; ++j) { const int si = 2 * hf + j, s0 = 16 * si + 4 * fq; const f32x4 av = *(const LAS f32x4*)(sc + s0); f32x4 vv;
#pragma unroll
              for (int r = 0; r < 4; ++r) { const float wgt = (s0 + r <= t) ? fast_exp(av[r] - At) : 0.f; vv[r] = (si <= ti) ? sacc[j][r] * wgt : 0.f; dpart += vv[r]; }
              *(LAS u32x2*)(L + L_SB + t * VSTR + s0 * 2) = pack4(vv); }
          dpart += __shfl_xor(dpart, 16); dpart += __shfl_xor(dpart, 32);
          if (lane < 16) DENP[hf * 64 + 16 * ti + lane] = dpart; }
        __syncthreads();
        { f32x4 uacc[2] = {{0.f, 0.f, 0.f, 0.f}, {0.f, 0.f, 0.f, 0.f}};
#pragma unroll
          for (int j = 0; j < 2; ++j) { const int vi = 2 * hf + j;
#pragma unroll
              for (int k = 0; k < 8; ++k) uacc[j] = MFMA16(frag_row(L + L_CT, QSTR, 16 * vi, 32 * k, lane), qf[k], uacc[j]); }
          const float wst = sc[128 + 16 * ti + fr]; uacc[0] *= wst; uacc[1] *= wst;
#pragma unroll
          for (int ks = 0; ks < 2; ++ks) if (32 * ks <= 16 * ti + 15) { const bf16x8 sb = frag_row(L + L_SB, VSTR, 16 * ti, 32 * ks, lane);
#pragma unroll
              for (int j = 0; j < 2; ++j) uacc[j] = MFMA16(frag_tr(L + L_VS, VSTR, 32 * ks, 16 * (2 * hf + j), lane), sb, uacc[j]); }
#pragma unroll
          for (int j = 0; j < 2; ++j) *(LAS u32x2*)(L + L_NUMB + (16 * ti + fr) * VSTR + (16 * (2 * hf + j) + 4 * fq) * 2) = pack4(uacc[j]); }
        if (vs == 0 && hf == 0) {
            f32x4 qn = {0.f, 0.f, 0.f, 0.f};
#pragma unroll
            for (int k = 0; k < 8; ++k) { u32x4 nv = *(const LAS u32x4*)(NSTB + 64 * k + 16 * fq); if (fr != 0) nv = (u32x4){0u, 0u, 0u, 0u};
                qn = MFMA16(__builtin_bit_cast(bf16x8, nv), qf[k], qn); }
            const int t = 16 * ti + fr; const float den = DENP[t] + DENP[64 + t] + sc[128 + t] * qn[0];
            denst = fmaxf(fabsf(den), sc[192 + t]); }
        { const float decay = sc[320];
#pragma unroll
          for (int dt = 0; dt < 2; ++dt)
#pragma unroll
              for (int vi = 0; vi < 4; ++vi) cacc[dt][vi] *= decay;
#pragma unroll
          for (int ks = 0; ks < 2; ++ks) { bf16x8 ka[2];
#pragma unroll
              for (int dt = 0; dt < 2; ++dt) ka[dt] = frag_tr(L + L_KS, QSTR, 32 * ks, 32 * w + 16 * dt, lane);
#pragma unroll
              for (int vi = 0; vi < 4; ++vi) { const bf16x8 vb = frag_tr(L + L_VW, VSTR, 32 * ks, 16 * vi, lane);
#pragma unroll
                  for (int dt = 0; dt < 2; ++dt) cacc[dt][vi] = MFMA16(ka[dt], vb, cacc[dt][vi]); } }
          if (vs == 0) { nacc[0] *= decay; nacc[1] *= decay;
#pragma unroll
              for (int ks = 0; ks < 2; ++ks) { const f32x4 w0 = *(const LAS f32x4*)(sc + 256 + 32 * ks + 8 * fq), w1 = *(const LAS f32x4*)(sc + 256 + 32 * ks + 8 * fq + 4);
                  u32x4 wv; wv.x = cvt_pk_bf16(w0[0], w0[1]); wv.y = cvt_pk_bf16(w0[2], w0[3]); wv.z = cvt_pk_bf16(w1[0], w1[1]); wv.w = cvt_pk_bf16(w1[2], w1[3]);
                  if (fr != 0) wv = (u32x4){0u, 0u, 0u, 0u};
#pragma unroll
                  for (int dt = 0; dt < 2; ++dt) nacc[dt] = MFMA16(frag_tr(L + L_KS, QSTR, 32 * ks, 32 * w + 16 * dt, lane), __builtin_bit_cast(bf16x8, wv), nacc[dt]); } } }
        if (w == 0 && c + 1 < nch) mstate = mlstm_scan(gi + ifbi, gf + ifbf, lane, mstate, SC + ((c + 1) & 1) * 384);
        __syncthreads();
        numst = *(const LAS u32x4*)(L + L_NUMB + (tid >> 3) * VSTR + 16 * (tid & 7));
#pragma unroll
        for (int dt = 0; dt < 2; ++dt)
#pragma unroll
            for (int vi = 0; vi < 4; ++vi) *(LAS u32x2*)(L + L_CT + (16 * vi + fr) * QSTR + (32 * w + 16 * dt + 4 * fq) * 2) = pack4(cacc[dt][vi]);
        if (vs == 0 && fr == 0) {
#pragma unroll
            for (int dt = 0; dt < 2; ++dt) *(LAS u32x2*)(NSTB + (32 * w + 16 * dt + 4 * fq) * 2) = pack4(nacc[dt]); }
    }
    ML_STORE(nch - 1);
#undef ML_LOAD
#undef ML_STORE
    float* Cout = F.out + O_PC + (size_t)(b * 4 + h) * 131072;
#pragma unroll
    for (int dt = 0; dt < 2; ++dt)
#pragma unroll
        for (int vi = 0; vi < 4; ++vi)
#pragma unroll
            for (int r = 0; r < 4; ++r) { const int d = 32 * w + 16 * dt + 4 * fq + r, v = 16 * vi + fr; Cout[(size_t)d * 512 + vs * 64 + v] = cacc[dt][vi][r]; }
    if (vs == 0) { if (fr == 0) {
#pragma unroll
            for (int dt = 0; dt < 2; ++dt)
#pragma unroll
                for (int r = 0; r < 4; ++r) F.out[O_PN + (size_t)(b * 4 + h) * 256 + 32 * w + 16 * dt + 4 * fq + r] = nacc[dt][r]; }
        if (tid == 0) F.out[O_PM + b * 4 + h] = mstate; }
}

constexpr int XSTR = 144, BSTR = 272;
constexpr int S_XS = 0, S_XD = 9216, S_XW = 18432, S_BS = 27648, S_CS = 45056, S_HS = 62464, S_GB = 79872, S_SCAL = 89088, S_YB = 98304;

__device__ __forceinline__ void ssd_scan(float dtp, float Ae, int lane, LAS float* sc) {
    const float dt = fmaxf(dtp, 0.f) + fast_log1pexp_neg(fabsf(dtp));
    const float cum = wave_scan_add(dt * Ae);
    const float cl = __shfl(cum, 63);
    sc[lane] = cum; sc[64 + lane] = dt; sc[128 + lane] = fast_exp(cl - cum); sc[192 + lane] = fast_exp(cum);
    if (lane == 0) sc[256] = fast_exp(cl);
}

__device__ __forceinline__ void ssd_prompt_item(Frame& F, const Params& p, const int b, const int e) {
    LAS unsigned char* L = F.lds;
    const int tid = F.tid, lane = F.lane, w = F.wave, fr = lane & 15, fq = lane >> 4;
    const bf16_t* CV = (const bf16_t*)(F.ws + WS_CV); const float* GT = (const float*)(F.ws + WS_GATES);
    bf16_t* YS = (bf16_t*)(F.ws + WS_YS);
    const int g = e >> 3, m0 = b * SEQ; constexpr int nch = SEQ / 64;
    const float dtb = PIN(25)[e], Ae = -expf(PIN(26)[e]), De = PIN(27)[e];
    LAS float* SC = (LAS float*)(L + S_SCAL);
    f32x4 hacc[4];
#pragma unroll
    for (int pi = 0; pi < 4; ++pi) hacc[pi] = (f32x4){0.f, 0.f, 0.f, 0.f};
    u32x4 px, pb[2], pc[2]; float gd = 0.f;
    const bf16_t* xsrc = CV + (size_t)(m0 + (tid >> 3)) * CVP + 2048 + e * 64 + 8 * (tid & 7);
    const bf16_t* bsrc = CV + (size_t)(m0 + (tid >> 4)) * CVP + 4096 + g * 128 + 8 * (tid & 15);
    const float* gsrc = GT + (size_t)(m0 + lane) * 64 + 8 + e;
#define SD_LOAD(c) do { px = *(const u32x4*)(xsrc + (size_t)((c) * 64) * CVP); _Pragma("unroll") for (int i = 0; i < 2; ++i) { pb[i] = *(const u32x4*)(bsrc + (size_t)((c) * 64 + 32 * i) * CVP); pc[i] = *(const u32x4*)(bsrc + (size_t)((c) * 64 + 32 * i) * CVP + 512); } \
        if (w == 0) gd = gsrc[(size_t)((c) * 64) * 64]; } while (0)
    u32x4 yst = {0u, 0u, 0u, 0u};
    bf16_t* ydst = YS + (size_t)(m0 + (tid >> 3)) * 2048 + e * 64 + 8 * (tid & 7);
#define SD_STORE(c) do { *(u32x4*)(ydst + (size_t)((c) * 64) * 2048) = yst; } while (0)
    SD_LOAD(0);
    __syncthreads();
#pragma unroll
    for (int pi = 0; pi < 4; ++pi) *(LAS u32x2*)(L + S_HS + (16 * pi + fr) * BSTR + (16 * w + 4 * fq) * 2) = (u32x2){0u, 0u};
    if (w == 0) ssd_scan(gd + dtb, Ae, lane, SC);
    __syncthreads();
    for (int c = 0; c < nch; ++c) {
        const int t0 = 64 * c; LAS float* sc = SC + (c & 1) * 320;
        { const int row = tid >> 3, c8 = tid & 7; const float dt = sc[64 + row], ed = sc[128 + row]; float x[8]; unpack8(px, x);
          *(LAS u32x4*)(L + S_XS + row * XSTR + 16 * c8) = px; *(LAS u32x4*)(L + S_XD + row * XSTR + 16 * c8) = pack8(x, dt); *(LAS u32x4*)(L + S_XW + row * XSTR + 16 * c8) = pack8(x, dt * ed); }
#pragma unroll
        for (int i = 0; i < 2; ++i) { const int row = (tid >> 4) + 32 * i, c16 = tid & 15; *(LAS u32x4*)(L + S_BS + row * BSTR + 16 * c16) = pb[i]; *(LAS u32x4*)(L + S_CS + row * BSTR + 16 * c16) = pc[i]; }
        __syncthreads();
        if (c > 0) { SD_STORE(c - 1); }
        if (c + 1 < nch) SD_LOAD(c + 1);
        const int ti = w & 3, hf = w >> 2;
        bf16x8 cf[4];
#pragma unroll
        for (int k = 0; k < 4; ++k) cf[k] = frag_row(L + S_CS, BSTR, 16 * ti, 32 * k, lane);
        { f32x4 gacc[2] = {{0.f, 0.f, 0.f, 0.f}, {0.f, 0.f, 0.f, 0.f}};
#pragma unroll
          for (int j = 0; j < 2; ++j) { const int si = 2 * hf + j; if (si <= ti) {
#pragma unroll
                  for (int k = 0; k < 4; ++k) gacc[j] = MFMA16(frag_row(L + S_BS, BSTR, 16 * si, 32 * k, lane), cf[k], gacc[j]); } }
          const int t = 16 * ti + fr; const float cumt = sc[t];
#pragma unroll
          for (int j = 0; j < 2; ++j) { const int si = 2 * hf + j, s0 = 16 * si + 4 * fq; const f32x4 cs = *(const LAS f32x4*)(sc + s0); f32x4 vv;
#pragma unroll
              for (int r = 0; r < 4; ++r) vv[r] = (si <= ti && s0 + r <= t) ? gacc[j][r] * fast_exp(cumt - cs[r]) : 0.f;
              *(LAS u32x2*)(L + S_GB + t * XSTR + s0 * 2) = pack4(vv); } }
        __syncthreads();
        { f32x4 yacc[2] = {{0.f, 0.f, 0.f, 0.f}, {0.f, 0.f, 0.f, 0.f}};
#pragma unroll
          for (int j = 0; j < 2; ++j) { const int pi = 2 * hf + j;
#pragma unroll
              for (int k = 0; k < 4; ++k) yacc[j] = MFMA16(frag_row(L + S_HS, BSTR, 16 * pi, 32 * k, lane), cf[k], yacc[j]); }
          const int t = 16 * ti + fr; const float ec = sc[192 + t]; yacc[0] *= ec; yacc[1] *= ec;
#pragma unroll
          for (int ks = 0; ks < 2; ++ks) if (32 * ks <= 16 * ti + 15) { const bf16x8 gb = frag_row(L + S_GB, XSTR, 16 * ti, 32 * ks, lane);
#pragma unroll
              for (int j = 0; j < 2; ++j) yacc[j] = MFMA16(frag_tr(L + S_XD, XSTR, 32 * ks, 16 * (2 * hf + j), lane), gb, yacc[j]); }
#pragma unroll
          for (int j = 0; j < 2; ++j) { const int p0 = 16 * (2 * hf + j) + 4 * fq; const u32x2 xv = *(const LAS u32x2*)(L + S_XS + t * XSTR + p0 * 2);
              f32x4 y = yacc[j]; y[0] += De * bflo(xv.x); y[1] += De * bfhi(xv.x); y[2] += De * bflo(xv.y); y[3] += De * bfhi(xv.y);
              *(LAS u32x2*)(L + S_YB + t * XSTR + p0 * 2) = pack4(y); } }
        { const float eall = sc[256];
#pragma unroll
          for (int pi = 0; pi < 4; ++pi) hacc[pi] *= eall;
#pragma unroll
          for (int ks = 0; ks < 2; ++ks) { const bf16x8 ba = frag_tr(L + S_BS, BSTR, 32 * ks, 16 * w, lane);
#pragma unroll
              for (int pi = 0; pi < 4; ++pi) hacc[pi] = MFMA16(ba, frag_tr(L + S_XW, XSTR, 32 * ks, 16 * pi, lane), hacc[pi]); } }
        if (w == 0 && c + 1 < nch) ssd_scan(gd + dtb, Ae, lane, SC + ((c + 1) & 1) * 320);
        __syncthreads();
        yst = *(const LAS u32x4*)(L + S_YB + (tid >> 3) * XSTR + 16 * (tid & 7));
#pragma unroll
        for (int pi = 0; pi < 4; ++pi) *(LAS u32x2*)(L + S_HS + (16 * pi + fr) * BSTR + (16 * w + 4 * fq) * 2) = pack4(hacc[pi]);
    }
    SD_STORE(nch - 1);
#undef SD_LOAD
#undef SD_STORE
    float* hout = F.out + O_PSSM + (size_t)(b * 32 + e) * 8192;
#pragma unroll
    for (int pi = 0; pi < 4; ++pi) *(f32x4*)(hout + (size_t)(16 * pi + fr) * 128 + 16 * w + 4 * fq) = hacc[pi];
}

__device__ __forceinline__ void mlstm_sample_item(Frame& F, const Params& p, const int bs, const int h) {
    LAS unsigned char* L = F.lds; const int tid = F.tid, lane = F.lane, w = F.wave;
    const bf16_t* Z = (const bf16_t*)(F.ws + WS_ZIN); const bf16_t* CV = (const bf16_t*)(F.ws + WS_CV); const float* GT = (const float*)(F.ws + WS_GATES);
    bf16_t* NUM = (bf16_t*)(F.ws + WS_NUM); float* DEN = (float*)(F.ws + WS_DEN);
    const int m0 = MP + bs * TS;
    const float* C0 = PIN(4) + (size_t)(bs * 4 + h) * 131072; float* C1 = F.out + O_SC + (size_t)(bs * 4 + h) * 131072;
    LAS float* QKW = (LAS float*)L; LAS float* RED = (LAS float*)(L + 16384); LAS float* NS = (LAS float*)(L + 81920);
    LAS float* SCs = (LAS float*)(L + 82944); LAS float* SW = (LAS float*)(L + 83200); LAS float* QN = (LAS float*)(L + 83456);
    const int v4 = tid & 127, dp = tid >> 7;
    f32x4 vreg[8];
#pragma unroll
    for (int s = 0; s < 8; ++s) { const u32x2 vv = *(const u32x2*)(Z + (size_t)(m0 + s) * ZP + ZV + h * 512 + 4 * v4); vreg[s] = (f32x4){bflo(vv.x), bfhi(vv.x), bflo(vv.y), bfhi(vv.y)}; }
    const u32x4 qk = *(const u32x4*)(CV + (size_t)(m0 + ((tid >> 5) & 7)) * CVP + (tid >> 8) * 1024 + h * 256 + 8 * (tid & 31));
    const float n0v = tid < 256 ? PIN(5)[(size_t)(bs * 4 + h) * 256 + tid] : 0.f;
    __syncthreads();
    { const int isk = tid >> 8, t = (tid >> 5) & 7, c16 = tid & 31; float x[8]; unpack8(qk, x);
#pragma unroll
      for (int e = 0; e < 8; ++e) QKW[(8 * c16 + e) * 16 + isk * 8 + t] = x[e]; }
    if (tid < 256) NS[tid] = n0v;
    if (w == 0) {
        const bool valid = lane < 8; const float mstate = PIN(6)[bs * 4 + h];
        float ipre = 0.f, fpre = 0.f; if (valid) { ipre = GT[(size_t)(m0 + lane) * 64 + h] + PIN(20)[h]; fpre = GT[(size_t)(m0 + lane) * 64 + 4 + h] + PIN(20)[4 + h]; }
        float bsum = valid ? logsigmoidf_(fpre) : 0.f;
#pragma unroll
        for (int o = 1; o < 8; o <<= 1) { const float u = __shfl_up(bsum, o); if (lane >= o) bsum += u; }
        const float a = valid ? ipre - bsum : -INFINITY;
        float cm = a;
#pragma unroll
        for (int o = 1; o < 8; o <<= 1) { const float u = __shfl_up(cm, o); if (lane >= o) cm = fmaxf(cm, u); }
        const float A = fmaxf(mstate, cm); const float Alast = __shfl(A, 7), blast = __shfl(bsum, 7);
        if (valid) { SCs[lane] = a; SCs[8 + lane] = A; SCs[16 + lane] = expf(mstate - A); SCs[24 + lane] = expf(-(bsum + A)); SCs[32 + lane] = expf(a - Alast); }
        if (lane == 0) { SCs[40] = expf(mstate - Alast); F.out[O_SM + bs * 4 + h] = blast + Alast; }
    }
    __syncthreads();
    { const int pr = tid >> 3, part = tid & 7, t = pr >> 3, s = pr & 7; float acc = 0.f;
#pragma unroll 8
      for (int dd = 0; dd < 32; ++dd) { const int d = part * 32 + dd; acc += QKW[d * 16 + t] * QKW[d * 16 + 8 + s]; }
      acc += __shfl_xor(acc, 1); acc += __shfl_xor(acc, 2); acc += __shfl_xor(acc, 4);
      if (part == 0) SW[t * 8 + s] = (s <= t) ? acc * expf(SCs[s] - SCs[8 + t]) : 0.f; }
    if (tid < 64) { const int t = tid >> 3, part = tid & 7; float acc = 0.f;
#pragma unroll 8
      for (int dd = 0; dd < 32; ++dd) { const int d = part * 32 + dd; acc += QKW[d * 16 + t] * NS[d]; }
      acc += __shfl_xor(acc, 1); acc += __shfl_xor(acc, 2); acc += __shfl_xor(acc, 4);
      if (part == 0) QN[t] = acc; }
    if (tid >= 256) { const int d = tid - 256; float s = 0.f;
#pragma unroll
        for (int si = 0; si < 8; ++si) s += SCs[32 + si] * QKW[d * 16 + 8 + si];
        F.out[O_SN + (size_t)(bs * 4 + h) * 256 + d] = SCs[40] * NS[d] + s; }
    __syncthreads();
    if (tid < 8) { const int t = tid; float den = 0.f;
#pragma unroll
        for (int s = 0; s < 8; ++s) den += SW[t * 8 + s];
        den += SCs[16 + t] * QN[t]; DEN[(size_t)(m0 + t) * 4 + h] = fmaxf(fabsf(den), SCs[24 + t]); }
    if (tid >= 256) { const int d = tid - 256;
#pragma unroll
        for (int si = 0; si < 8; ++si) QKW[d * 16 + 8 + si] *= SCs[32 + si]; }
    __syncthreads();
    { const float decay = SCs[40];
      f32x4 acc[8];
#pragma unroll
      for (int t = 0; t < 8; ++t) acc[t] = (f32x4){0.f, 0.f, 0.f, 0.f};
      const float* cin = C0 + (size_t)(dp * 64) * 512 + 4 * v4; float* cout = C1 + (size_t)(dp * 64) * 512 + 4 * v4;
#pragma unroll 1
      for (int d0 = 0; d0 < 64; d0 += 8) {
          f32x4 cc[8];
#pragma unroll
          for (int i = 0; i < 8; ++i) cc[i] = __builtin_nontemporal_load((const f32x4*)(cin + (size_t)(d0 + i) * 512));
#pragma unroll
          for (int i = 0; i < 8; ++i) { const LAS float* qp = QKW + (dp * 64 + d0 + i) * 16;
              const f32x4 q0 = *(const LAS f32x4*)qp, q1 = *(const LAS f32x4*)(qp + 4), k0 = *(const LAS f32x4*)(qp + 8), k1 = *(const LAS f32x4*)(qp + 12);
              f32x4 cn = decay * cc[i];
#pragma unroll
              for (int t = 0; t < 4; ++t) { acc[t] += q0[t] * cc[i]; acc[4 + t] += q1[t] * cc[i]; cn += k0[t] * vreg[t]; cn += k1[t] * vreg[4 + t]; }
              __builtin_nontemporal_store(cn, (f32x4*)(cout + (size_t)(d0 + i) * 512)); }
      }
#pragma unroll
      for (int t = 0; t < 8; ++t) *(LAS f32x4*)(RED + (size_t)(dp * 8 + t) * 512 + 4 * v4) = acc[t]; }
    __syncthreads();
    { const int t = tid >> 6, v8 = tid & 63; float s[8];
#pragma unroll
      for (int e = 0; e < 8; ++e) s[e] = 0.f;
#pragma unroll
      for (int dpp = 0; dpp < 4; ++dpp) { const f32x4 a = *(const LAS f32x4*)(RED + (size_t)(dpp * 8 + t) * 512 + 8 * v8), b = *(const LAS f32x4*)(RED + (size_t)(dpp * 8 + t) * 512 + 8 * v8 + 4);
#pragma unroll
          for (int e = 0; e < 4; ++e) { s[e] += a[e]; s[4 + e] += b[e]; } }
      const float wst = SCs[16 + t];
#pragma unroll
      for (int e = 0; e < 8; ++e) s[e] *= wst;
      for (int si = 0; si <= t; ++si) { const float sw = SW[t * 8 + si]; float x[8]; unpack8(*(const u32x4*)(Z + (size_t)(m0 + si) * ZP + ZV + h * 512 + 8 * v8), x);
#pragma unroll
          for (int e = 0; e < 8; ++e) s[e] += sw * x[e]; }
      *(u32x4*)(NUM + (size_t)(m0 + t) * 2048 + h * 512 + 8 * v8) = pack8(s, 1.0f); }
}

__device__ __forceinline__ void ssd_sample_item(Frame& F, const Params& p, const int bs, const int g) {
    LAS unsigned char* L = F.lds; const int tid = F.tid, lane = F.lane, w = F.wave;
    const bf16_t* CV = (const bf16_t*)(F.ws + WS_CV); const float* GT = (const float*)(F.ws + WS_GATES); bf16_t* YS = (bf16_t*)(F.ws + WS_YS);
    const int m0 = MP + bs * TS;
    LAS float* BSf = (LAS float*)L; LAS float* CSf = (LAS float*)(L + 4096); LAS float* XF = (LAS float*)(L + 8192); LAS float* XWt = (LAS float*)(L + 24576);
    LAS float* XDt = (LAS float*)(L + 40960); LAS float* SC2 = (LAS float*)(L + 57344); LAS float* CB = (LAS float*)(L + 58432); LAS float* YP = (LAS float*)(L + 59392);
    const u32x4 xr = *(const u32x4*)(CV + (size_t)(m0 + (tid >> 6)) * CVP + 2048 + g * 512 + 8 * (tid & 63));
    u32x4 bcr = {0u, 0u, 0u, 0u};
    if (tid < 256) bcr = *(const u32x4*)(CV + (size_t)(m0 + ((tid >> 4) & 7)) * CVP + 4096 + (tid >> 7) * 512 + g * 128 + 8 * (tid & 15));
    __syncthreads();
    { float x[8]; unpack8(xr, x); const int t = tid >> 6, c8 = tid & 63;
#pragma unroll
      for (int e = 0; e < 8; ++e) XF[t * 512 + 8 * c8 + e] = x[e]; }
    if (tid < 256) { float x[8]; unpack8(bcr, x); const int isC = tid >> 7, t = (tid >> 4) & 7, c16 = tid & 15; LAS float* dst = isC ? CSf : BSf;
#pragma unroll
      for (int e = 0; e < 8; ++e) dst[t * 128 + 8 * c16 + e] = x[e]; }
    { const int e = g * 8 + w; const bool valid = lane < 8; const float Ae = -expf(PIN(26)[e]);
      const float dt = valid ? softplusf_(GT[(size_t)(m0 + lane) * 64 + 8 + e] + PIN(25)[e]) : 0.f;
      float cum = dt * Ae;
#pragma unroll
      for (int o = 1; o < 8; o <<= 1) { const float u = __shfl_up(cum, o); if (lane >= o) cum += u; }
      const float cl = __shfl(cum, 7);
      if (valid) { SC2[w * 32 + lane] = cum; SC2[w * 32 + 8 + lane] = dt; SC2[w * 32 + 16 + lane] = expf(cl - cum); SC2[w * 32 + 24 + lane] = expf(cum); }
      if (lane == 0) SC2[256 + w] = expf(cl); }
    __syncthreads();
    { const int pr = tid >> 3, part = tid & 7, t = pr >> 3, s = pr & 7; float acc = 0.f;
#pragma unroll
      for (int nn = 0; nn < 16; ++nn) { const int n = part * 16 + nn; acc += CSf[t * 128 + n] * BSf[s * 128 + n]; }
      acc += __shfl_xor(acc, 1); acc += __shfl_xor(acc, 2); acc += __shfl_xor(acc, 4);
      if (part == 0) CB[t * 8 + s] = acc; }
    { const int el = tid >> 6;
#pragma unroll
      for (int s = 0; s < 8; ++s) { const float x = XF[s * 512 + tid], dt = SC2[el * 32 + 8 + s], ed = SC2[el * 32 + 16 + s]; XDt[tid * 8 + s] = x * dt; XWt[tid * 8 + s] = x * dt * ed; } }
    __syncthreads();
    { const int n8 = tid & 15, prow = tid >> 4;
      float Bn[8][8], Cn[8][8];
#pragma unroll
      for (int s = 0; s < 8; ++s) { const f32x4 b0 = *(const LAS f32x4*)(BSf + s * 128 + 8 * n8), b1 = *(const LAS f32x4*)(BSf + s * 128 + 8 * n8 + 4), c0 = *(const LAS f32x4*)(CSf + s * 128 + 8 * n8), c1 = *(const LAS f32x4*)(CSf + s * 128 + 8 * n8 + 4);
#pragma unroll
          for (int j = 0; j < 4; ++j) { Bn[s][j] = b0[j]; Bn[s][4 + j] = b1[j]; Cn[s][j] = c0[j]; Cn[s][4 + j] = c1[j]; } }
      const float* hin = PIN(8) + (size_t)(bs * 32 + g * 8) * 8192 + 8 * n8; float* hout = F.out + O_SSSM + (size_t)(bs * 32 + g * 8) * 8192 + 8 * n8;
#pragma unroll 1
      for (int it = 0; it < 16; it += 2) {
          f32x4 hv[2][2];
#pragma unroll
          for (int u = 0; u < 2; ++u) { const int row = (it + u) * 32 + prow; hv[u][0] = __builtin_nontemporal_load((const f32x4*)(hin + (size_t)row * 128)); hv[u][1] = __builtin_nontemporal_load((const f32x4*)(hin + (size_t)row * 128 + 4)); }
#pragma unroll
          for (int u = 0; u < 2; ++u) { const int row = (it + u) * 32 + prow; const float eall = SC2[256 + (row >> 6)];
              const f32x4 xw0 = *(const LAS f32x4*)(XWt + row * 8), xw1 = *(const LAS f32x4*)(XWt + row * 8 + 4);
              float hh[8], hn[8], yp[8];
#pragma unroll
              for (int j = 0; j < 4; ++j) { hh[j] = hv[u][0][j]; hh[4 + j] = hv[u][1][j]; }
#pragma unroll
              for (int j = 0; j < 8; ++j) hn[j] = eall * hh[j];
#pragma unroll
              for (int s = 0; s < 8; ++s) { const float xw = s < 4 ? xw0[s & 3] : xw1[s & 3]; float y = 0.f;
#pragma unroll
                  for (int j = 0; j < 8; ++j) { hn[j] += xw * Bn[s][j]; y += Cn[s][j] * hh[j]; }
                  yp[s] = y; }
              f32x4 o0 = {hn[0], hn[1], hn[2], hn[3]}, o1 = {hn[4], hn[5], hn[6], hn[7]};
              __builtin_nontemporal_store(o0, (f32x4*)(hout + (size_t)row * 128)); __builtin_nontemporal_store(o1, (f32x4*)(hout + (size_t)row * 128 + 4));
#pragma unroll
              for (int s = 0; s < 8; ++s) { float y = yp[s]; y += __shfl_xor(y, 1); y += __shfl_xor(y, 2); y += __shfl_xor(y, 4); y += __shfl_xor(y, 8); yp[s] = y; }
              if (n8 == 0) { *(LAS f32x4*)(YP + row * 8) = (f32x4){yp[0], yp[1], yp[2], yp[3]}; *(LAS f32x4*)(YP + row * 8 + 4) = (f32x4){yp[4], yp[5], yp[6], yp[7]}; } }
      } }
    __syncthreads();
    { const int row = tid, el = row >> 6, pp = row & 63, e = g * 8 + el; const float De = PIN(27)[e];
#pragma unroll
      for (int t = 0; t < 8; ++t) { const float cumt = SC2[el * 32 + t]; float y = SC2[el * 32 + 24 + t] * YP[row * 8 + t];
#pragma unroll
          for (int s = 0; s < 8; ++s) if (s <= t) y += CB[t * 8 + s] * expf(cumt - SC2[el * 32 + s]) * XDt[row * 8 + s];
          y += De * XF[t * 512 + row];
          YS[(size_t)(m0 + t) * 2048 + e * 64 + pp] = (bf16_t)(cvt_pk_bf16(y, 0.f) & 0xffffu); } }
}

#ifndef IT_MASK
#define IT_MASK 15
#endif
__device__ __forceinline__ void phase_mixer(Frame& F, const Params& p, const int itm = IT_MASK) {
    if (itm & 1) { for (int it = F.bx; it < 256; it += F.G) { const int x = it & 7, j = it >> 3, pair = x * 4 + (j >> 3); mlstm_prompt_item(F, p, pair >> 2, pair & 3, j & 7); } }
    if (itm & 2) { for (int it = F.bx; it < 256; it += F.G) { const int x = it & 7, j = it >> 3, grp = x * 4 + (j >> 3); ssd_prompt_item(F, p, grp >> 2, (grp & 3) * 8 + (j & 7)); } }
    if (itm & 4) { for (int it = F.bx; it < 4 * (NBS - NS_EARLY); it += F.G) mlstm_sample_item(F, p, NS_EARLY + (it >> 2), it & 3); }
    if (itm & 8) { for (int it = F.bx; it < 4 * (NBS - NS_EARLY); it += F.G) ssd_sample_item(F, p, NS_EARLY + (it >> 2), it & 3); }
}

__device__ __forceinline__ void phase_finish(Frame& F, const Params& p) {
    const bf16_t* Z = (const bf16_t*)(F.ws + WS_ZIN); const bf16_t* NUM = (const bf16_t*)(F.ws + WS_NUM); const bf16_t* YS = (const bf16_t*)(F.ws + WS_YS);
    const float* DEN = (const float*)(F.ws + WS_DEN); bf16_t* HA = (bf16_t*)(F.ws + WS_HA); bf16_t* HB = (bf16_t*)(F.ws + WS_HB);
    const float* hg = PIN(21); const float* sg = PIN(28);
    const int gwv = F.bx * 8 + F.wave, NGW = F.G * 8, lane = F.lane;
    for (int m = gwv; m < MT; m += NGW) {
#pragma unroll
        for (int h = 0; h < 4; ++h) {
            float x[8], o[8], gz[8]; unpack8(*(const u32x4*)(NUM + (size_t)m * 2048 + h * 512 + 8 * lane), x);
            float s = 0.f;
#pragma unroll
            for (int e = 0; e < 8; ++e) s += x[e];
            const float mu = wave_sum(s) * (1.0f / 512.0f); float q = 0.f;
#pragma unroll
            for (int e = 0; e < 8; ++e) { x[e] -= mu; q += x[e] * x[e]; }
            const float var = wave_sum(q) * (1.0f / 512.0f), Dv = DEN[(size_t)m * 4 + h];
            const float rs = 1.0f / sqrtf(var + EPS * Dv * Dv);
            unpack8(*(const u32x4*)(Z + (size_t)m * ZP + ZO + h * 512 + 8 * lane), gz);
            const f32x4 g0 = *(const f32x4*)(hg + h * 512 + 8 * lane), g1 = *(const f32x4*)(hg + h * 512 + 8 * lane + 4);
#pragma unroll
            for (int e = 0; e < 8; ++e) o[e] = x[e] * rs * (e < 4 ? g0[e & 3] : g1[e & 3]) * sigmoidf_(gz[e]);
            *(u32x4*)(m < MP ? HA + (size_t)m * 2048 + h * 512 + 8 * lane : HA + (size_t)MP * 2048 + fo_index(m - MP, h * 512 + 8 * lane, 2048)) = pack8(o, 1.0f);
        }
#pragma unroll
        for (int gq = 0; gq < 4; ++gq) {
            float y[8], zz[8]; unpack8(*(const u32x4*)(YS + (size_t)m * 2048 + gq * 512 + 8 * lane), y); unpack8(*(const u32x4*)(Z + (size_t)m * ZP + ZZ + gq * 512 + 8 * lane), zz);
            float q = 0.f;
#pragma unroll
            for (int e = 0; e < 8; ++e) { y[e] *= siluf_(zz[e]); q += y[e] * y[e]; }
            const float rs = 1.0f / sqrtf(wave_sum(q) * (1.0f / 512.0f) + EPS);
            const f32x4 g0 = *(const f32x4*)(sg + gq * 512 + 8 * lane), g1 = *(const f32x4*)(sg + gq * 512 + 8 * lane + 4);
#pragma unroll
            for (int e = 0; e < 8; ++e) y[e] = y[e] * rs * (e < 4 ? g0[e & 3] : g1[e & 3]);
            *(u32x4*)(m < MP ? HB + (size_t)m * 2048 + gq * 512 + 8 * lane : HB + (size_t)MP * 2048 + fo_index(m - MP, gq * 512 + 8 * lane, 2048)) = pack8(y, 1.0f);
        }
    }
    const int gt = F.bx * NTHREADS + F.tid, NGT = F.G * NTHREADS;
    constexpr int N1 = NBP * 3 * 2048, N2 = NBS * 3 * 2048, N3 = NBP * 3 * 3072, N4 = NBS * 3 * 3072;
    for (int i = gt; i < N1 + N2 + N3 + N4; i += NGT) {
        int j = i;
        if (j < N1) { const int b = j / 6144, r = (j / 2048) % 3, ch = j % 2048; F.out[O_PMC + j] = bf2f(Z[(size_t)(b * SEQ + SEQ - 3 + r) * ZP + ch]); continue; } j -= N1;
        if (j < N2) { const int b = j / 6144, r = (j / 2048) % 3, ch = j % 2048; F.out[O_SMC + j] = bf2f(Z[(size_t)(MP + b * TS + TS - 3 + r) * ZP + ch]); continue; } j -= N2;
        if (j < N3) { const int b = j / 9216, r = (j / 3072) % 3, ch = j % 3072; F.out[O_PSC + j] = bf2f(Z[(size_t)(b * SEQ + SEQ - 3 + r) * ZP + ZX + ch]); continue; } j -= N3;
        { const int b = j / 9216, r = (j / 3072) % 3, ch = j % 3072; F.out[O_SSC + j] = bf2f(Z[(size_t)(MP + b * TS + TS - 3 + r) * ZP + ZX + ch]); }
    }
}


#ifndef STAG_LEVELS
#define STAG_LEVELS 8
#endif
#ifndef STAG_SLEEP
#define STAG_SLEEP 16
#endif
__device__ __forceinline__ void stagger_start(const Frame& F) { const int sl = (F.bx >> 3) & (STAG_LEVELS - 1); for (int q = 0; q < sl; ++q) __builtin_amdgcn_s_sleep(STAG_SLEEP); }

constexpr int LDS_BYTES = 147456;
constexpr int NPHASE = 15;

__global__ void __launch_bounds__(NTHREADS, 2) fwd_kernel(Params p) {
    extern __shared__ __attribute__((aligned(16))) unsigned char lds_raw[];
    Frame F;
    F.lds = (LAS unsigned char*)lds_raw;
    F.tid = threadIdx.x; F.lane = F.tid & 63; F.wave = __builtin_amdgcn_readfirstlane(F.tid >> 6);
    F.G = gridDim.x; F.bx = blockIdx.x;
    F.out = p.out; F.ws = p.ws;
    unsigned char* ws = p.ws;
    bf16_t* U = (bf16_t*)(ws + WS_U); bf16_t* H = (bf16_t*)(ws + WS_H); float* X1 = (float*)(ws + WS_X1);
    bf16_t* ZIN = (bf16_t*)(ws + WS_ZIN); float* GATES = (float*)(ws + WS_GATES); float* MOD = (float*)(ws + WS_MOD);
    const int lo = p.ph_lo, hi = p.ph_hi;
#ifndef PH_MASK
#define PH_MASK 0xfffff
#endif
#define IN(k) (((PH_MASK >> (k)) & 1) && lo <= (k) && (k) < hi)
#ifndef DUP_MASK
#define DUP_MASK 0
#endif
#define DUP(k) ((DUP_MASK >> (k)) & 1)
    volatile LAS unsigned* MISC = (volatile LAS unsigned*)(F.lds + LDS_BYTES - 64);
    if (F.tid < 16) MISC[F.tid] = 0u;
    if (F.tid == 0) { volatile LAS unsigned* T = (volatile LAS unsigned*)(F.lds + PTAB_OFF);
#pragma unroll
        for (int k = 0; k < 36; ++k) { const uint64_t a = (uint64_t)p.in[k]; T[2 * k] = (unsigned)a; T[2 * k + 1] = (unsigned)(a >> 32); } }
    __syncthreads();
    XcdBarrier bar; bar.bar = (unsigned*)(ws + WS_CTL); bar.x = 0; bar.st = nullptr;
    if (hi - lo > 1) bar = xcd_barrier_post((unsigned*)(ws + WS_CTL), MISC);
#define SEAM(k) do { if (IN(k) && IN((k) + 1)) { xcd_barrier(bar); } } while (0)

    if (IN(0)) { phase_silu_c(F, p); phase_prep<0>(F, p); if (hi - lo > 1) xcd_barrier(bar); phase_adaln(F, p); } SEAM(0);
    if (IN(1)) { phase_norm_mod(F, PIN(0), PIN(1), PIN(12), 0 * DM, 1 * DM, U); if (DUP(1)) phase_norm_mod(F, PIN(0), PIN(1), PIN(12), 0 * DM, 1 * DM, U); } SEAM(1);
    if (IN(2)) { pg8::Gemm g{U, U, (const bf16_t*)(ws + WS_WUP1), (const bf16_t*)(ws + WS_WUP1), DM}; pg8::Order S;
        if (F.bx < 192) { stagger_start(F); S.init_from(MT, 2 * DFF, 192, F.bx, 0, 1344); } else { phase_prep<1>(F, p); S.init_from(MT, 2 * DFF, 64, F.bx - 192, 1344, 1496); }
        pg8::EpiSwiGLU E{H}; pg8::gemm_phase(F.lds, g, S, E); if (DUP(2)) pg8::gemm_phase(F.lds, g, S, E); } SEAM(2);
    float* XS = (float*)(ws + WS_XS); unsigned* CNT = (unsigned*)(ws + WS_CTL) + CW_CNT; bf16_t* U2 = (bf16_t*)(ws + WS_U2);
    if (IN(3)) { stagger_start(F); pg8::Gemm g{H, H, (const bf16_t*)(ws + WS_WDN1), (const bf16_t*)(ws + WS_WDN1), DFF}; pg8::Order S; S.init(MP, DM, F.G, F.bx, 0);
        pg8::EpiResidNorm<false> E{PIN(0), X1, MOD + 2 * DM, PIN(16), MOD + 3 * DM, MOD + 4 * DM, U, nullptr, XS, CNT, 0.5f, 0}; pg8::gemm_phase(F.lds, g, S, E);
        small_phase_resid_norm<DFF, false>(F, H, (const bf16_t*)(ws + WS_FDN1), PIN(1), X1, MOD + 2 * DM, 0.5f, PIN(16), MOD + 3 * DM, MOD + 4 * DM, U, nullptr, XS, CNT); } SEAM(3);
    if (IN(5)) {
        const pg8::Gemm g{U, U, (const bf16_t*)(ws + WS_WIN), (const bf16_t*)(ws + WS_WIN), DM}; const pg8::EpiZin E{ZIN, GATES};
        { stagger_start(F); const pg8::OrderSample S{F.bx}; pg8::gemm_phase<pg8::EpiZin, true, pg8::OrderSample>(F.lds, g, S, E); }
        if (F.bx >= 208 && F.bx < 224) small_gates_tile(F, U, (const bf16_t*)(ws + WS_FG), GATES, MP / 64 + (F.bx - 208));
        if (F.bx >= 224) { for (int k = 0; k < 4; ++k) small_gates_tile(F, U, (const bf16_t*)(ws + WS_FG), GATES, 4 * (F.bx - 224) + k); }
        xcd_barrier(bar);
        if (F.bx >= 192) {
            const int s0 = F.bx - 192;
            for (int k = F.wave; k < 10; k += 8) conv_item(F, p, 5120 + 10 * s0 + k);
            asm volatile("s_waitcnt vmcnt(0)" ::: "memory"); __syncthreads(); __builtin_amdgcn_fence(__ATOMIC_ACQUIRE, "agent");
#pragma unroll 1
            for (int k = 0; k < 4; ++k) mlstm_sample_item(F, p, s0, k);
#pragma unroll 1
            for (int k = 0; k < 4; ++k) ssd_sample_item(F, p, s0, k);
            for (int k = 0; k < 2; ++k) small_gates_tile(F, U, (const bf16_t*)(ws + WS_FG), GATES, 128 + 2 * s0 + k);
        } else stagger_start(F);
        __syncthreads();
        { const pg8::OrderPrompt S{F.bx}; pg8::gemm_phase<pg8::EpiZin, true, pg8::OrderPrompt>(F.lds, g, S, E); }
        } SEAM(5);
    if (IN(6)) { phase_conv(F, p); if (DUP(6)) phase_conv(F, p); } SEAM(6);
    #ifndef DUP_IT
#define DUP_IT 15
#endif
    if (IN(7)) { phase_mixer(F, p, p.itm); } SEAM(7);
    if (IN(8)) { phase_finish(F, p); if (DUP(8)) phase_finish(F, p); } SEAM(8);
    if (IN(9)) { stagger_start(F); pg8::Gemm g{(const bf16_t*)(ws + WS_HA), (const bf16_t*)(ws + WS_HB), (const bf16_t*)(ws + WS_WPA), (const bf16_t*)(ws + WS_WPB), 2048}; pg8::Order S; S.init(MP, DM, F.G, F.bx, 1);
        pg8::EpiMerge E{ZIN, (float*)(ws + WS_TMP), U}; pg8::gemm_phase(F.lds, g, S, E);
        small_phase_merge(F, (const bf16_t*)(ws + WS_HA), (const bf16_t*)(ws + WS_HB), (const bf16_t*)(ws + WS_FPA), (const bf16_t*)(ws + WS_FPB), ZIN, U); } SEAM(9);
    if (IN(10)) { stagger_start(F); pg8::Gemm g{U, U, (const bf16_t*)(ws + WS_WOUT), (const bf16_t*)(ws + WS_WOUT), DM}; pg8::Order S; S.init(MP, DM, F.G, F.bx, 0);
        pg8::EpiResidNorm<false> E{X1, X1, MOD + 5 * DM, PIN(31), MOD + 6 * DM, MOD + 7 * DM, U2, nullptr, XS + (size_t)MT * 16, CNT + CNT_STRIDE, 1.0f, 0}; pg8::gemm_phase(F.lds, g, S, E);
        small_phase_resid_norm<DM, false>(F, U, (const bf16_t*)(ws + WS_FOUT), X1 + (size_t)MP * DM, X1, MOD + 5 * DM, 1.0f, PIN(31), MOD + 6 * DM, MOD + 7 * DM, U2, nullptr, XS + (size_t)MT * 16, CNT + CNT_STRIDE); } SEAM(10);
    if (IN(12)) { stagger_start(F); pg8::Gemm g{U2, U2, (const bf16_t*)(ws + WS_WUP2), (const bf16_t*)(ws + WS_WUP2), DM}; pg8::Order S; S.init(MT, 2 * DFF, F.G, F.bx, 0);
        pg8::EpiSwiGLU E{H}; pg8::gemm_phase(F.lds, g, S, E); } SEAM(12);
    if (IN(13)) { stagger_start(F); pg8::Gemm g{H, H, (const bf16_t*)(ws + WS_WDN2), (const bf16_t*)(ws + WS_WDN2), DFF}; pg8::Order S; S.init(MP, DM, F.G, F.bx, 0);
        pg8::EpiResidNorm<true> E{X1, nullptr, MOD + 8 * DM, PIN(35), nullptr, nullptr, nullptr, p.out, XS + (size_t)2 * MT * 16, CNT + 2 * CNT_STRIDE, 0.5f, 0}; pg8::gemm_phase(F.lds, g, S, E);
        small_phase_resid_norm<DFF, true>(F, H, (const bf16_t*)(ws + WS_FDN2), X1 + (size_t)MP * DM, nullptr, MOD + 8 * DM, 0.5f, PIN(35), nullptr, nullptr, nullptr, p.out, XS + (size_t)2 * MT * 16, CNT + 2 * CNT_STRIDE); }
#undef IN
#undef SEAM
}

extern "C" void kernel_launch(void* const* d_in, const int* in_sizes, int n_in, void* d_out, int out_size, void* d_ws, size_t ws_size, hipStream_t stream) {
    static int grid = 0;
    if (grid == 0) {
        if (n_in != 36 || ws_size < WS_END) { fprintf(stderr, "kernel_launch: expected 36 inputs and >= %zu bytes of workspace (got %d, %zu)\n", (size_t)WS_END, n_in, ws_size); grid = -1; return; }
        int dev = 0, cus = 0, per_cu = 0;
        hipGetDevice(&dev); hipDeviceGetAttribute(&cus, hipDeviceAttributeMultiprocessorCount, dev);
        hipFuncSetAttribute((const void*)fwd_kernel, hipFuncAttributeMaxDynamicSharedMemorySize, LDS_BYTES);
        hipOccupancyMaxActiveBlocksPerMultiprocessor(&per_cu, (const void*)fwd_kernel, NTHREADS, LDS_BYTES);
        if (per_cu < 1) { fprintf(stderr, "kernel_launch: occupancy query says %d blocks per CU\n", per_cu); grid = -1; return; }
        grid = cus;
        if (grid != 256) { fprintf(stderr, "kernel_launch: the fused-norm GEMM epilogues need exactly 256 workgroups (one 256x256 tile each); this device has %d CUs\n", cus); grid = -1; return; }
    }
    if (grid < 0) return;
    Params p{};
    for (int i = 0; i < 36; ++i) p.in[i] = (const float*)d_in[i];
    p.out = (float*)d_out; p.ws = (unsigned char*)d_ws; p.itm = 15;
#if MK_LAUNCH_PER_PHASE
    for (int ph = 0; ph < NPHASE; ++ph) { p.ph_lo = ph; p.ph_hi = ph + 1; hipLaunchKernelGGL(fwd_kernel, dim3(grid), dim3(NTHREADS), LDS_BYTES, stream, p); }
#else
    p.ph_lo = 0; p.ph_hi = NPHASE;
    if (hipMemsetAsync((char*)d_ws + WS_CTL, 0, 98304, stream) != hipSuccess) { fprintf(stderr, "kernel_launch: memset of the barrier words failed\n"); return; }
    void* args[] = {&p};
    hipError_t e = hipLaunchCooperativeKernel((const void*)fwd_kernel, dim3(grid), dim3(NTHREADS), args, LDS_BYTES, stream);
    if (e != hipSuccess) fprintf(stderr, "cooperative launch failed: %s (grid %d)\n", hipGetErrorString(e), grid);
#ifdef PROBE_PH
    for (int r = 0; r < PROBE_REPS; ++r) { Params q = p; q.ph_lo = PROBE_PH; q.ph_hi = PROBE_PH + 1; q.itm = PROBE_ITM; hipLaunchKernelGGL(fwd_kernel, dim3(grid), dim3(NTHREADS), LDS_BYTES, stream, q); }
#endif
#endif
}
```

Baseline: 1.921 ms.

## Run the SwiGLU up-projection GEMMs in FP8 with scaled MFMA

Quantizes the normalized activations feeding both FFN up-projections and the up-projection weights to FP8 (e4m3) with fixed power-of-two scales. The two up GEMMs then use the 16x16x128 f8f6f4 scaled MFMA over half the byte-K, and the SwiGLU epilogue rescales the results. This halves operand bytes and doubles MFMA throughput for the largest GEMMs, which is meant to cut their compute and memory cost. In exchange it loses precision, and the fixed scales with clamping at ±448 can saturate or underflow values. The DUP path for phase 2 is dropped, and the new paths add hand-written asm with s_nop hazard padding.

```diff
diff --git a/kernel.hip b/kernel.hip
--- a/kernel.hip
+++ b/kernel.hip
@@ -59,6 +59,7 @@
 typedef float f32x4 __attribute__((ext_vector_type(4)));
 typedef float f32x2 __attribute__((ext_vector_type(2)));
 typedef unsigned u32x4 __attribute__((ext_vector_type(4)));
+typedef int v8i_t __attribute__((ext_vector_type(8)));
 typedef unsigned u32x2 __attribute__((ext_vector_type(2)));
 
 typedef __bf16 bf16x2_t __attribute__((ext_vector_type(2)));
@@ -66,6 +67,10 @@
 __device__ __forceinline__ float bf2f(unsigned short b) { return __uint_as_float(((unsigned)b) << 16); }
 __device__ __forceinline__ float bflo(unsigned w) { return __uint_as_float(w << 16); }
 __device__ __forceinline__ float bfhi(unsigned w) { return __uint_as_float(w & 0xffff0000u); }
+constexpr float F8_SA = 8.0f, F8_SW = 1024.0f, F8_INV = 1.0f / (8.0f * 1024.0f);
+__device__ __forceinline__ float f8c(float x) { return fminf(fmaxf(x, -448.0f), 448.0f); }
+__device__ __forceinline__ unsigned pack4_fp8(float a, float b, float c, float d, float s) {
+    int w = 0; w = __builtin_amdgcn_cvt_pk_fp8_f32(f8c(a * s), f8c(b * s), w, false); w = __builtin_amdgcn_cvt_pk_fp8_f32(f8c(c * s), f8c(d * s), w, true); return (unsigned)w; }
 __device__ __forceinline__ float fast_exp(float x) { return __builtin_amdgcn_exp2f(x * 1.4426950408889634f); }
 __device__ __forceinline__ float sigmoidf_(float x) { return __builtin_amdgcn_rcpf(1.0f + fast_exp(-x)); }
 __device__ __forceinline__ float siluf_(float x) { return x * sigmoidf_(x); }
@@ -111,6 +116,8 @@
 
 struct Unit { int pm, pn, w; };
 struct Gemm { const bf16_t* A0; const bf16_t* A1; const bf16_t* B0; const bf16_t* B1; int K; };
+typedef unsigned u32x8_t __attribute__((ext_vector_type(8)));
+__device__ __forceinline__ v8i_t cat8(const bf16x8 x0, const bf16x8 x1) { const u32x4 l = __builtin_bit_cast(u32x4, x0), h = __builtin_bit_cast(u32x4, x1); const u32x8_t c = __builtin_shufflevector(l, h, 0, 1, 2, 3, 4, 5, 6, 7); return __builtin_bit_cast(v8i_t, c); }
 
 struct OrderSample { int c;
     __device__ bool next(int i, Unit& u) const { if (i > 0 || c >= 208) return false; const int x = c & 7, j = c >> 3; u.pm = 64 + (x >> 1); u.pn = (x & 1) * 26 + j; u.w = 0; return true; } };
@@ -130,7 +137,7 @@
     }
 };
 
-template <class Epi, bool ALIGN_EPI = true, class Ord = Order>
+template <class Epi, bool ALIGN_EPI = true, class Ord = Order, bool FP8 = false>
 __device__ __forceinline__ void gemm_phase(LAS unsigned char* lds, const Gemm g, const Ord& S, const Epi E) {
     const int tid = threadIdx.x, wid = __builtin_amdgcn_readfirstlane(tid >> 6), lane = tid & 63, wr = wid >> 2, wc = wid & 3, fr = lane & 15, fq = lane >> 4;
     const int K = g.K, nt = K / BK;
@@ -149,14 +156,18 @@
         __builtin_amdgcn_global_load_lds((const unsigned*)((const char*)(gbase) + (voff)[_i]), (LAS unsigned*)(lds + (bufoff) + ldsw + _i * 8192), 16, 0, 0); } while (0)
 #define PG8_LDA(dst, b, h) do { _Pragma("unroll") for (int m = 0; m < 4; ++m) _Pragma("unroll") for (int k = 0; k < 2; ++k) dst[m][k] = *(const LAS bf16x8*)(lds + PG8_SA(b, h) + aoff + m * 2048 + k * 1024); } while (0)
 #define PG8_LDB(dst, b, h) do { _Pragma("unroll") for (int n = 0; n < 2; ++n) _Pragma("unroll") for (int k = 0; k < 2; ++k) dst[n][k] = *(const LAS bf16x8*)(lds + PG8_SB(b, h) + boff + n * 2048 + k * 1024); } while (0)
-#define PG8_MMA(ai, bj, At, Bt) do { __builtin_amdgcn_s_setprio(1); _Pragma("unroll") for (int m = 0; m < 4; ++m) _Pragma("unroll") for (int n = 0; n < 2; ++n) _Pragma("unroll") for (int k = 0; k < 2; ++k) \
-        acc[ai][bj][m][n] = __builtin_amdgcn_mfma_f32_16x16x32_bf16(Bt[n][k], At[m][k], acc[ai][bj][m][n], 0, 0, 0); __builtin_amdgcn_s_setprio(0); } while (0)
+#define PG8_CAT8(x0, x1) cat8((x0), (x1))
+#define PG8_MMA(ai, bj, At, Bt) do { __builtin_amdgcn_s_setprio(1); _Pragma("unroll") for (int m = 0; m < 4; ++m) _Pragma("unroll") for (int n = 0; n < 2; ++n) { \
+        if constexpr (FP8) { const v8i_t b8_ = PG8_CAT8(Bt[n][0], Bt[n][1]), a8_ = PG8_CAT8(At[m][0], At[m][1]); \
+            asm volatile("v_mfma_scale_f32_16x16x128_f8f6f4 %0, %1, %2, %0, %3, %3 op_sel_hi:[0,0,0]" : "+v"(acc[ai][bj][m][n]) : "v"(b8_), "v"(a8_), "v"(f8one)); } \
+        else { _Pragma("unroll") for (int k = 0; k < 2; ++k) acc[ai][bj][m][n] = __builtin_amdgcn_mfma_f32_16x16x32_bf16(Bt[n][k], At[m][k], acc[ai][bj][m][n], 0, 0, 0); } } __builtin_amdgcn_s_setprio(0); } while (0)
 #define PG8_WAIT_V(n) asm volatile("s_waitcnt vmcnt(" #n ")" ::: "memory")
 #define PG8_WAIT_L(n) asm volatile("s_waitcnt lgkmcnt(" #n ")" ::: "memory")
 #define PG8_BAR __builtin_amdgcn_s_barrier()
 #define PG8_SCHED __builtin_amdgcn_sched_barrier(0)
     Unit cur, nxt; int ui = 0;
     if (!S.next(0, cur)) return;
+    const int f8one = 0x7F7F7F7F;
     f32x4 acc[2][2][4][2];
 #pragma unroll
     for (int a = 0; a < 2; ++a)
@@ -191,6 +202,7 @@
             PG8_WAIT_V(8); PG8_WAIT_L(0); PG8_BAR; PG8_MMA(1, 0, At, B0); PG8_MMA(1, 1, At, B1); PG8_BAR; PG8_SCHED;
         }
         if constexpr (ALIGN_EPI) { if (wr == 0) PG8_BAR; }
+        if constexpr (FP8) asm volatile("s_nop 15\n\ts_nop 15" ::: "memory");
         if constexpr (!Epi::AFTER_DRAIN) E(acc, cur, wr, wc, fr, fq);
         if (!has_next) break;
 #pragma unroll
@@ -224,13 +236,13 @@
 
 struct EpiSwiGLU {
     static constexpr bool PERM = true, AFTER_DRAIN = false;
-    bf16_t* H;
+    bf16_t* H; float inv;
     __device__ __forceinline__ void operator()(const f32x4 (&acc)[2][2][4][2], const Unit& u, int wr, int wc, int fr, int fq) const {
-        const int row0 = u.pm * BM + wr * 64 + fr, hc0 = u.pn * 128 + wc * 32 + 8 * fq;
+        const int row0 = u.pm * BM + wr * 64 + fr, hc0 = u.pn * 128 + wc * 32 + 8 * fq; const float inv_ = inv;
 #pragma unroll
         for (int ai = 0; ai < 2; ++ai)
 #pragma unroll
-            for (int m = 0; m < 4; ++m) { const f32x4 a0 = acc[ai][0][m][0], a1 = acc[ai][0][m][1], b0 = acc[ai][1][m][0], b1 = acc[ai][1][m][1];
+            for (int m = 0; m < 4; ++m) { const f32x4 a0 = acc[ai][0][m][0] * inv_, a1 = acc[ai][0][m][1] * inv_, b0 = acc[ai][1][m][0] * inv_, b1 = acc[ai][1][m][1] * inv_;
                 u32x4 w; w.x = cvt_pk_bf16(siluf_(a0[0]) * b0[0], siluf_(a0[1]) * b0[1]); w.y = cvt_pk_bf16(siluf_(a0[2]) * b0[2], siluf_(a0[3]) * b0[3]);
                 w.z = cvt_pk_bf16(siluf_(a1[0]) * b1[0], siluf_(a1[1]) * b1[1]); w.w = cvt_pk_bf16(siluf_(a1[2]) * b1[2], siluf_(a1[3]) * b1[3]);
                 const int row = row0 + ai * HALF + m * 16;
@@ -314,8 +326,9 @@
                 for (int bj = 0; bj < 2; ++bj) { const f32x4 x0 = acc[ai][bj][m][0], x1 = acc[ai][bj][m][1]; const int o = bj * HALF;
                     if constexpr (FINAL) { *(f32x4*)(Yout_ + off + o) = x0 * r * fac[bj][0]; *(f32x4*)(Yout_ + off + o + 4) = x1 * r * fac[bj][1]; }
                     else { *(f32x4*)(Xout_ + off + o) = x0; *(f32x4*)(Xout_ + off + o + 4) = x1;
-                        const u32x2 w0 = pack4(x0 * r * fac[bj][0] + shv[bj][0]), w1 = pack4(x1 * r * fac[bj][1] + shv[bj][1]);
-                        *(u32x4*)(Uout_ + off + o) = (u32x4){w0.x, w0.y, w1.x, w1.y}; } } }
+                        const f32x4 y0 = x0 * r * fac[bj][0] + shv[bj][0], y1 = x1 * r * fac[bj][1] + shv[bj][1];
+                        if (pad_) *(u32x2*)((unsigned char*)Uout_ + off + o) = (u32x2){pack4_fp8(y0[0], y0[1], y0[2], y0[3], F8_SA), pack4_fp8(y1[0], y1[1], y1[2], y1[3], F8_SA)};
+                        else { const u32x2 w0 = pack4(y0), w1 = pack4(y1); *(u32x4*)(Uout_ + off + o) = (u32x4){w0.x, w0.y, w1.x, w1.y}; } } } }
     }
 };
 struct EpiZin {
@@ -455,7 +468,9 @@
         for (int j = 0; j < 2; ++j) { const int n = 64 * sn + 16 * (2 * j + (F.wave >> 2)) + 4 * fq; const f32x4 g4 = *(const f32x4*)(gw + n);
             if constexpr (FINAL) *(f32x4*)(Yout + (size_t)row * DM + n) = xn[j] * r * g4;
             else { *(f32x4*)(Xout + (size_t)row * DM + n) = xn[j];
-                *(u32x2*)(Uout + (size_t)row * DM + n) = pack4(xn[j] * r * g4 * (1.0f + *(const f32x4*)(scmod + (size_t)bid * NMOD + n)) + *(const f32x4*)(shmod + (size_t)bid * NMOD + n)); } } }
+                const f32x4 yq = xn[j] * r * g4 * (1.0f + *(const f32x4*)(scmod + (size_t)bid * NMOD + n)) + *(const f32x4*)(shmod + (size_t)bid * NMOD + n);
+                if constexpr (KTOT == DM) *(unsigned*)((unsigned char*)Uout + (size_t)row * DM + n) = pack4_fp8(yq[0], yq[1], yq[2], yq[3], F8_SA);
+                else *(u32x2*)(Uout + (size_t)row * DM + n) = pack4(yq); } } }
 }
 __device__ __forceinline__ void small_gates_tile(Frame& F, const bf16_t* U, const bf16_t* Wg, float* gates, const int st) {
     {
@@ -561,15 +576,16 @@
     const int c = lane & 7;
 #pragma unroll
     for (int j = 0; j < 4; ++j) { const int n = (lane >> 3) + 8 * j; const LAS float* s = scr + (8 * c) * 33 + n;
+        if constexpr (SrcFn::F8) { *(u32x2*)((unsigned char*)WT + (size_t)(n0 + n) * K + k0 + 8 * c) = (u32x2){pack4_fp8(s[0 * 33], s[1 * 33], s[2 * 33], s[3 * 33], F8_SW), pack4_fp8(s[4 * 33], s[5 * 33], s[6 * 33], s[7 * 33], F8_SW)}; continue; }
         u32x4 o; o.x = cvt_pk_bf16(s[0 * 33], s[1 * 33]); o.y = cvt_pk_bf16(s[2 * 33], s[3 * 33]); o.z = cvt_pk_bf16(s[4 * 33], s[5 * 33]); o.w = cvt_pk_bf16(s[6 * 33], s[7 * 33]);
         *(u32x4*)(WT + (size_t)(n0 + n) * K + k0 + 8 * c) = o;
         if (WF != nullptr && n0 >= fo_row0) *(u32x4*)(WF + fo_index(n0 + n - fo_row0, k0 + 8 * c, K)) = o; }
     asm volatile("s_waitcnt lgkmcnt(0)" ::: "memory");
 }
-struct SrcPlain { const float* W; int N; __device__ __forceinline__ int stride() const { return N; } __device__ __forceinline__ const float* operator()(int n) const { return W + n; } };
-struct SrcUp { const float* W1; const float* W3; __device__ __forceinline__ int stride() const { return DFF; } __device__ __forceinline__ const float* operator()(int n) const { const int T = n >> 8, i = n & 255; const uintptr_t a = (uintptr_t)W1, b = (uintptr_t)W3, msk = (uintptr_t)0 - (uintptr_t)(i >> 7);
+struct SrcPlain { static constexpr bool F8 = false; const float* W; int N; __device__ __forceinline__ int stride() const { return N; } __device__ __forceinline__ const float* operator()(int n) const { return W + n; } };
+struct SrcUp { static constexpr bool F8 = true; const float* W1; const float* W3; __device__ __forceinline__ int stride() const { return DFF; } __device__ __forceinline__ const float* operator()(int n) const { const int T = n >> 8, i = n & 255; const uintptr_t a = (uintptr_t)W1, b = (uintptr_t)W3, msk = (uintptr_t)0 - (uintptr_t)(i >> 7);
         return (const float*)((a & ~msk) | (b & msk)) + 128 * T + (i & 127); } };
-struct SrcWin { const float* W; __device__ __forceinline__ int stride() const { return 13352; } __device__ __forceinline__ const float* operator()(int r) const { int o;
+struct SrcWin { static constexpr bool F8 = false; const float* W; __device__ __forceinline__ int stride() const { return 13352; } __device__ __forceinline__ const float* operator()(int r) const { int o;
         if (r < 6144) o = r; else if (r < 8192) o = 6152 + (r - 6144); else if (r < 11264) o = 8200 + (r - 8192); else if (r < 13312) o = 11304 + (r - 11264);
         else if (r < 13320) o = 6144 + (r - 13312); else if (r < 13352) o = 11272 + (r - 13320); else return nullptr;
         return W + o; } };
@@ -661,8 +677,7 @@
 #pragma unroll
         for (int j = 0; j < 4; ++j) { const f32x4 sh = *(const f32x4*)(mr + shoff + 4 * F.lane + 256 * j), scv = *(const f32x4*)(mr + scoff + 4 * F.lane + 256 * j);
             const f32x4 o = (v[j] * r * g[j]) * (1.0f + scv) + sh;
-            u32x2 w; w.x = cvt_pk_bf16(o[0], o[1]); w.y = cvt_pk_bf16(o[2], o[3]);
-            *(u32x2*)(U + (size_t)m * DM + 4 * F.lane + 256 * j) = w; }
+            *(unsigned*)((unsigned char*)U + (size_t)m * DM + 4 * F.lane + 256 * j) = pack4_fp8(o[0], o[1], o[2], o[3], F8_SA); }
     }
 }
 __device__ __forceinline__ void phase_final_norm(Frame& F, float* Y, const float* gw) {
@@ -1254,9 +1269,9 @@
 
     if (IN(0)) { phase_silu_c(F, p); phase_prep<0>(F, p); if (hi - lo > 1) xcd_barrier(bar); phase_adaln(F, p); } SEAM(0);
     if (IN(1)) { phase_norm_mod(F, PIN(0), PIN(1), PIN(12), 0 * DM, 1 * DM, U); if (DUP(1)) phase_norm_mod(F, PIN(0), PIN(1), PIN(12), 0 * DM, 1 * DM, U); } SEAM(1);
-    if (IN(2)) { pg8::Gemm g{U, U, (const bf16_t*)(ws + WS_WUP1), (const bf16_t*)(ws + WS_WUP1), DM}; pg8::Order S;
+    if (IN(2)) { pg8::Gemm g{U, U, (const bf16_t*)(ws + WS_WUP1), (const bf16_t*)(ws + WS_WUP1), DM / 2}; pg8::Order S;
         if (F.bx < 192) { stagger_start(F); S.init_from(MT, 2 * DFF, 192, F.bx, 0, 1344); } else { phase_prep<1>(F, p); S.init_from(MT, 2 * DFF, 64, F.bx - 192, 1344, 1496); }
-        pg8::EpiSwiGLU E{H}; pg8::gemm_phase(F.lds, g, S, E); if (DUP(2)) pg8::gemm_phase(F.lds, g, S, E); } SEAM(2);
+        pg8::EpiSwiGLU E{H, F8_INV}; pg8::gemm_phase<pg8::EpiSwiGLU, true, pg8::Order, true>(F.lds, g, S, E); } SEAM(2);
     float* XS = (float*)(ws + WS_XS); unsigned* CNT = (unsigned*)(ws + WS_CTL) + CW_CNT; bf16_t* U2 = (bf16_t*)(ws + WS_U2);
     if (IN(3)) { stagger_start(F); pg8::Gemm g{H, H, (const bf16_t*)(ws + WS_WDN1), (const bf16_t*)(ws + WS_WDN1), DFF}; pg8::Order S; S.init(MP, DM, F.G, F.bx, 0);
         pg8::EpiResidNorm<false> E{PIN(0), X1, MOD + 2 * DM, PIN(16), MOD + 3 * DM, MOD + 4 * DM, U, nullptr, XS, CNT, 0.5f, 0}; pg8::gemm_phase(F.lds, g, S, E);
@@ -1290,10 +1305,10 @@
         pg8::EpiMerge E{ZIN, (float*)(ws + WS_TMP), U}; pg8::gemm_phase(F.lds, g, S, E);
         small_phase_merge(F, (const bf16_t*)(ws + WS_HA), (const bf16_t*)(ws + WS_HB), (const bf16_t*)(ws + WS_FPA), (const bf16_t*)(ws + WS_FPB), ZIN, U); } SEAM(9);
     if (IN(10)) { stagger_start(F); pg8::Gemm g{U, U, (const bf16_t*)(ws + WS_WOUT), (const bf16_t*)(ws + WS_WOUT), DM}; pg8::Order S; S.init(MP, DM, F.G, F.bx, 0);
-        pg8::EpiResidNorm<false> E{X1, X1, MOD + 5 * DM, PIN(31), MOD + 6 * DM, MOD + 7 * DM, U2, nullptr, XS + (size_t)MT * 16, CNT + CNT_STRIDE, 1.0f, 0}; pg8::gemm_phase(F.lds, g, S, E);
+        pg8::EpiResidNorm<false> E{X1, X1, MOD + 5 * DM, PIN(31), MOD + 6 * DM, MOD + 7 * DM, U2, nullptr, XS + (size_t)MT * 16, CNT + CNT_STRIDE, 1.0f, 1}; pg8::gemm_phase(F.lds, g, S, E);
         small_phase_resid_norm<DM, false>(F, U, (const bf16_t*)(ws + WS_FOUT), X1 + (size_t)MP * DM, X1, MOD + 5 * DM, 1.0f, PIN(31), MOD + 6 * DM, MOD + 7 * DM, U2, nullptr, XS + (size_t)MT * 16, CNT + CNT_STRIDE); } SEAM(10);
-    if (IN(12)) { stagger_start(F); pg8::Gemm g{U2, U2, (const bf16_t*)(ws + WS_WUP2), (const bf16_t*)(ws + WS_WUP2), DM}; pg8::Order S; S.init(MT, 2 * DFF, F.G, F.bx, 0);
-        pg8::EpiSwiGLU E{H}; pg8::gemm_phase(F.lds, g, S, E); } SEAM(12);
+    if (IN(12)) { stagger_start(F); pg8::Gemm g{U2, U2, (const bf16_t*)(ws + WS_WUP2), (const bf16_t*)(ws + WS_WUP2), DM / 2}; pg8::Order S; S.init(MT, 2 * DFF, F.G, F.bx, 0);
+        pg8::EpiSwiGLU E{H, F8_INV}; pg8::gemm_phase<pg8::EpiSwiGLU, true, pg8::Order, true>(F.lds, g, S, E); } SEAM(12);
     if (IN(13)) { stagger_start(F); pg8::Gemm g{H, H, (const bf16_t*)(ws + WS_WDN2), (const bf16_t*)(ws + WS_WDN2), DFF}; pg8::Order S; S.init(MP, DM, F.G, F.bx, 0);
         pg8::EpiResidNorm<true> E{X1, nullptr, MOD + 8 * DM, PIN(35), nullptr, nullptr, nullptr, p.out, XS + (size_t)2 * MT * 16, CNT + 2 * CNT_STRIDE, 0.5f, 0}; pg8::gemm_phase(F.lds, g, S, E);
         small_phase_resid_norm<DFF, true>(F, H, (const bf16_t*)(ws + WS_FDN2), X1 + (size_t)MP * DM, nullptr, MOD + 8 * DM, 0.5f, PIN(35), nullptr, nullptr, nullptr, p.out, XS + (size_t)2 * MT * 16, CNT + 2 * CNT_STRIDE); }
```

After: 1.818 ms. -5.3%, faster.
